# Optimization experiments

Measured on AMD Instinct MI355X. Metric: run time of the kernel, lower is better.

The kernel has to match this reference:

```python
"""Bidirectional hybrid encoder trunk: DEPTH layers, each a single sandwich-normalised mixer sub-layer with two parallel token mixers.

Per layer:
  h = RMSNorm_pre(x)
  one combined input projection h @ W_in, whose columns are split into
    - mixer A (LongNet-style dilated sliding-window softmax attention, bidirectional, centred):
      3 head groups x 4 heads x 128 dims with (window, dilation) = (128,1), (512,4), (2048,16);
      partial rotary (theta 5e5) on the first 32 of 128 head dims; each query attends to
      offsets {-64d..64d step d} (keys gathered by stride via residue classes + banded blocks);
      the 3 group outputs are combined per head/position weighted by their softmax denominators
      (softmax over the groups' log-sum-exp values); then times SiLU(z_A) (width 512)
    - mixer B (GLA: gated linear attention, chunked, low-rank data-dependent decay), 4 heads,
      key dim 128 / value dim 256 per head; one forward scan (inclusive) + one backward scan
      (strictly future) with separate low-rank gate parameters, summed; per-head RMSNorm;
      times SiLU(z_B) (width 1024)
    - per-channel merge-gate logits (2 x D_MODEL) and the rank-16 gate down-projections of GLA
  each branch projected to D_MODEL, merged as sigmoid(g_A)*y_A + sigmoid(g_B)*y_B,
  one output projection, RMSNorm_post, residual add.
Input x: (BATCH, SEQ, D_MODEL) float32. Output: (BATCH, SEQ, D_MODEL).
"""
import jax, jax.numpy as jnp
from jax import lax
import numpy as np

D_MODEL = 1024
BATCH = 8
SEQ = 4096
DEPTH = 2

A_GROUPS = ((128, 1), (512, 4), (2048, 16))
A_HEADS = 4
A_HEAD_DIM = 128
A_WIDTH = A_HEADS * A_HEAD_DIM
ROPE_THETA = 500000.0
ROPE_DIM = A_HEAD_DIM // 4

B_HEADS = 4
B_KEY_DIM = D_MODEL // 2 // B_HEADS
B_VAL_DIM = D_MODEL // B_HEADS
B_KEY_WIDTH = B_HEADS * B_KEY_DIM
B_VAL_WIDTH = B_HEADS * B_VAL_DIM
GATE_RANK = 16
GATE_NORMALIZER = 16.0
GLA_CHUNK = 64

N_BRANCHES = 2
NORM_EPS = 1e-6
NEG_BIG = -1e30

IN_WIDTHS = (
    3 * len(A_GROUPS) * A_WIDTH,
    A_WIDTH,
    B_KEY_WIDTH,
    B_KEY_WIDTH,
    B_VAL_WIDTH,
    B_VAL_WIDTH,
    N_BRANCHES * D_MODEL,
    GATE_RANK,
    GATE_RANK,
)
IN_DIM = sum(IN_WIDTHS)


def rmsnorm(x, w):
    xf = x.astype(jnp.float32)
    y = xf * lax.rsqrt(jnp.mean(xf * xf, axis=-1, keepdims=True) + NORM_EPS)
    return (y * w.astype(jnp.float32)).astype(x.dtype)


def rope_partial(x, pos):
    inv_freq = ROPE_THETA ** (-jnp.arange(0, ROPE_DIM, 2, dtype=jnp.float32) / ROPE_DIM)
    ang = pos.astype(jnp.float32)[:, None] * inv_freq[None, :]
    cos = jnp.cos(ang)[None, :, None, :]
    sin = jnp.sin(ang)[None, :, None, :]
    xr = x[..., :ROPE_DIM].astype(jnp.float32)
    x1, x2 = jnp.split(xr, 2, axis=-1)
    rot = jnp.concatenate([x1 * cos - x2 * sin, x2 * cos + x1 * sin], axis=-1)
    return jnp.concatenate([rot.astype(x.dtype), x[..., ROPE_DIM:]], axis=-1)


def dilated_window_attention(q, k, v, dilation, half_span):
    """Each query i attends to keys i + dilation*m, |m| <= half_span, inside the sequence.
    q, k, v: (B, S, H, Dh). Returns output (B, S, H, Dh) and log-sum-exp (B, S, H) float32.
    Positions are split into `dilation` residue classes (contiguous stride gather); within a class
    the pattern is a band of half-width half_span, swept with banded blocks of size half_span."""
    B, S, H, Dh = q.shape
    L = S // dilation
    blk = half_span
    nb = -(-L // blk)
    Lp = nb * blk

    def to_classes(t):
        return t.reshape(B, L, dilation, H, Dh).transpose(0, 2, 3, 1, 4)

    qc = jnp.pad(to_classes(q), ((0, 0), (0, 0), (0, 0), (0, Lp - L), (0, 0)))
    qc = qc.reshape(B, dilation, H, nb, blk, Dh)

    def key_windows(t):
        tc = jnp.pad(to_classes(t), ((0, 0), (0, 0), (0, 0), (blk, Lp - L + blk), (0, 0)))
        tc = tc.reshape(B, dilation, H, nb + 2, blk, Dh)
        return jnp.concatenate([tc[:, :, :, :-2], tc[:, :, :, 1:-1], tc[:, :, :, 2:]], axis=4)

    kw = key_windows(k)
    vw = key_windows(v)

    s = jnp.einsum('bghnqe,bghnke->bghnqk', qc, kw).astype(jnp.float32) * (Dh ** -0.5)
    n_idx = jnp.arange(nb)[:, None, None]
    tq = n_idx * blk + jnp.arange(blk)[None, :, None]
    tk = (n_idx - 1) * blk + jnp.arange(3 * blk)[None, None, :]
    valid = (jnp.abs(tk - tq) <= half_span) & (tk >= 0) & (tk < L)
    s = jnp.where(valid, s, jnp.float32(NEG_BIG))
    lse = jax.nn.logsumexp(s, axis=-1)
    p = jnp.exp(s - lse[..., None])
    o = jnp.einsum('bghnqk,bghnke->bghnqe', p.astype(v.dtype), vw)

    o = o.reshape(B, dilation, H, Lp, Dh)[:, :, :, :L].transpose(0, 3, 1, 2, 4).reshape(B, S, H, Dh)
    lse = lse.reshape(B, dilation, H, Lp)[:, :, :, :L].transpose(0, 3, 1, 2).reshape(B, S, H)
    return o, lse


def gla_chunked(q, k, v, log_g, strict):
    """Gated linear attention, chunked form (float32).
    q, k, log_g: (B, H, S, dk); v: (B, H, S, dv). State S_t = diag(g_t) S_{t-1} + k_t^T v_t.
    strict=False: o_t = q_t S_t ; strict=True: o_t = q_t S_{t-1}."""
    B, H, S, dk = q.shape
    dv = v.shape[-1]
    C = GLA_CHUNK
    n = S // C
    q = q.reshape(B, H, n, C, dk)
    k = k.reshape(B, H, n, C, dk)
    v = v.reshape(B, H, n, C, dv)
    b = jnp.cumsum(log_g.reshape(B, H, n, C, dk), axis=3)
    q_dec = q * jnp.exp(b)
    k_inv = k * jnp.exp(-b)
    a = jnp.einsum('bhncd,bhnjd->bhncj', q_dec, k_inv)
    mask = jnp.tril(jnp.ones((C, C), dtype=bool), k=-1 if strict else 0)
    o_intra = jnp.einsum('bhncj,bhnje->bhnce', jnp.where(mask, a, 0.0), v)

    b_last = b[:, :, :, -1:, :]
    k_end = k * jnp.exp(b_last - b)
    chunk_decay = jnp.exp(b_last[:, :, :, 0, :])

    def step(state, xs):
        qd, ke, vv, dec = xs
        o = jnp.einsum('bhcd,bhde->bhce', qd, state)
        state = dec[..., None] * state + jnp.einsum('bhcd,bhce->bhde', ke, vv)
        return state, o

    xs = (jnp.moveaxis(q_dec, 2, 0), jnp.moveaxis(k_end, 2, 0),
          jnp.moveaxis(v, 2, 0), jnp.moveaxis(chunk_decay, 2, 0))
    _, o_inter = lax.scan(step, jnp.zeros((B, H, dk, dv), jnp.float32), xs)
    o = o_intra + jnp.moveaxis(o_inter, 0, 2)
    return o.reshape(B, H, S, dv)


def gla_gate(lr, w_up, b_up):
    logits = (jnp.einsum('bsr,rk->bsk', lr, w_up) + b_up).astype(jnp.float32)
    g = jax.nn.log_sigmoid(logits) / GATE_NORMALIZER
    Bsz, S, _ = g.shape
    return g.reshape(Bsz, S, B_HEADS, B_KEY_DIM).transpose(0, 2, 1, 3)


def hybrid_layer(x, pos, norm_pre, w_in, gate_up_fwd, gate_bias_fwd, gate_up_bwd, gate_bias_bwd,
                 gla_out_norm, w_branch_a, w_branch_b, w_out, norm_post):
    Bsz, S, _ = x.shape
    h = rmsnorm(x, norm_pre)
    proj = jnp.einsum('bsd,de->bse', h, w_in)
    splits = [int(c) for c in np.cumsum(IN_WIDTHS)[:-1]]
    a_qkv, z_a, qb, kb, vb, z_b, merge_logits, lr_f, lr_b = jnp.split(proj, splits, axis=-1)

    outs, lses = [], []
    a_qkv = a_qkv.reshape(Bsz, S, len(A_GROUPS), 3, A_HEADS, A_HEAD_DIM)
    for gi, (window, dilation) in enumerate(A_GROUPS):
        qg = rope_partial(a_qkv[:, :, gi, 0], pos)
        kg = rope_partial(a_qkv[:, :, gi, 1], pos)
        vg = a_qkv[:, :, gi, 2]
        o_g, lse_g = dilated_window_attention(qg, kg, vg, dilation, window // (2 * dilation))
        outs.append(o_g)
        lses.append(lse_g)
    w_groups = jax.nn.softmax(jnp.stack(lses, axis=0), axis=0)
    o_a = jnp.sum(w_groups[..., None] * jnp.stack(outs, axis=0).astype(jnp.float32), axis=0)
    y_a = o_a.reshape(Bsz, S, A_WIDTH).astype(x.dtype) * jax.nn.silu(z_a)

    def heads(t, d):
        return t.reshape(Bsz, S, B_HEADS, d).transpose(0, 2, 1, 3).astype(jnp.float32)
    q_gla = heads(qb, B_KEY_DIM) * (B_KEY_DIM ** -0.5)
    k_gla = heads(kb, B_KEY_DIM)
    v_gla = heads(vb, B_VAL_DIM)
    g_f = gla_gate(lr_f, gate_up_fwd, gate_bias_fwd)
    g_b = gla_gate(lr_b, gate_up_bwd, gate_bias_bwd)
    o_f = gla_chunked(q_gla, k_gla, v_gla, g_f, strict=False)
    flip = lambda t: jnp.flip(t, axis=2)
    o_bw = flip(gla_chunked(flip(q_gla), flip(k_gla), flip(v_gla), flip(g_b), strict=True))
    o_b = o_f + o_bw
    o_b = o_b * lax.rsqrt(jnp.mean(o_b * o_b, axis=-1, keepdims=True) + NORM_EPS) * gla_out_norm.astype(jnp.float32)
    y_b = o_b.transpose(0, 2, 1, 3).reshape(Bsz, S, B_VAL_WIDTH).astype(x.dtype) * jax.nn.silu(z_b)

    gate_a, gate_b = jnp.split(jax.nn.sigmoid(merge_logits), N_BRANCHES, axis=-1)
    merged = (gate_a * jnp.einsum('bse,ed->bsd', y_a, w_branch_a)
              + gate_b * jnp.einsum('bse,ed->bsd', y_b, w_branch_b))
    out = jnp.einsum('bsd,de->bse', merged, w_out)
    return x + rmsnorm(out, norm_post)


def setup_inputs(seed: int = 0) -> dict:
    key = jax.random.key(seed)
    ks = jax.random.split(key, 13)
    f32 = jnp.float32
    nrm = lambda k, shape, scale: jax.random.normal(k, shape, f32) * scale
    return {
        "x": nrm(ks[0], (BATCH, SEQ, D_MODEL), 1.0),
        "norm_pre": 1.0 + nrm(ks[1], (DEPTH, D_MODEL), 0.02),
        "w_in": nrm(ks[2], (DEPTH, D_MODEL, IN_DIM), D_MODEL ** -0.5),
        "gate_up_fwd": nrm(ks[3], (DEPTH, GATE_RANK, B_KEY_WIDTH), GATE_RANK ** -0.5),
        "gate_bias_fwd": nrm(ks[4], (DEPTH, B_KEY_WIDTH), 0.02),
        "gate_up_bwd": nrm(ks[5], (DEPTH, GATE_RANK, B_KEY_WIDTH), GATE_RANK ** -0.5),
        "gate_bias_bwd": nrm(ks[6], (DEPTH, B_KEY_WIDTH), 0.02),
        "gla_out_norm": 1.0 + nrm(ks[7], (DEPTH, B_VAL_DIM), 0.02),
        "w_branch_a": nrm(ks[8], (DEPTH, A_WIDTH, D_MODEL), A_WIDTH ** -0.5),
        "w_branch_b": nrm(ks[9], (DEPTH, B_VAL_WIDTH, D_MODEL), B_VAL_WIDTH ** -0.5),
        "w_out": nrm(ks[10], (DEPTH, D_MODEL, D_MODEL), D_MODEL ** -0.5),
        "norm_post": 1.0 + nrm(ks[11], (DEPTH, D_MODEL), 0.02),
    }


def reference(x, norm_pre, w_in, gate_up_fwd, gate_bias_fwd, gate_up_bwd, gate_bias_bwd,
              gla_out_norm, w_branch_a, w_branch_b, w_out, norm_post):
    pos = jnp.arange(x.shape[1], dtype=jnp.int32)
    for l in range(DEPTH):
        x = hybrid_layer(x, pos, norm_pre[l], w_in[l], gate_up_fwd[l], gate_bias_fwd[l],
                         gate_up_bwd[l], gate_bias_bwd[l], gla_out_norm[l], w_branch_a[l],
                         w_branch_b[l], w_out[l], norm_post[l])
    return x
```

## Files before the change

kernel.hip:

```cpp
#include <hip/hip_runtime.h>
#include <cstdio>
#include <cstdint>
__device__ __forceinline__ int fresh_lane() { int l; asm volatile("v_mbcnt_lo_u32_b32 %0, -1, 0\n\tv_mbcnt_hi_u32_b32 %0, -1, %0" : "=v"(l)); return l; }
namespace pg8 {
#define PG8_LAS __attribute__((address_space(3)))
typedef unsigned short bf16_t;
typedef short bf16x8 __attribute__((ext_vector_type(8)));
typedef float f32x4 __attribute__((ext_vector_type(4)));
typedef unsigned u32x4 __attribute__((ext_vector_type(4)));
constexpr int BM = 256, BK = 64, HALF = 128, HTB = HALF * BK * 2  , STAGE_BYTES = 8 * HTB, NXCD = 8, WGM = 8;

__host__ __device__ __forceinline__ int lds_byte(int r, int c) { const int st = (r >> 4) * 2 + (c >> 5), rr = r & 15, cc = c & 31, ob = rr * 64 + cc * 2; return st * 1024 + (ob ^ (((ob >> 9) & 1) << 5)); }
__host__ __device__ __forceinline__ void stage_rc(int b, int& R, int& C) { const int st = b / 1024, sb = b % 1024, swz = sb ^ (((sb >> 9) & 1) << 5); R = (st >> 1) * 16 + swz / 64; C = (st & 1) * 32 + (swz % 64) / 2; }
__host__ __device__ __forceinline__ int perm32(int rho) { const int n = rho >> 4, i = rho & 15; return 8 * (i >> 2) + 4 * n + (i & 3); }

struct Unit { int pm, pn; };
struct Gemm { const bf16_t* A; const bf16_t* Bt; int M, N, K; };

struct StaticOrder {
    int nM, nN, nwg, G, c;
    __host__ __device__ void init(int M, int N, int G_, int c_) { nM = M / BM; nN = N / BM; nwg = nM * nN; G = G_; c = c_; }
    __host__ __device__ bool next(int i, Unit& u) const {
        const long L = (long)i * G + c; if (L >= nwg) return false;
        int wgid = (int)L; { const int q = nwg / NXCD, r = nwg % NXCD, xcd = wgid % NXCD, off = wgid / NXCD; wgid = (xcd < r ? xcd * (q + 1) : r * (q + 1) + (xcd - r) * q) + off; }
        const int nig = WGM * nN, gid = wgid / nig, fm = gid * WGM, gsz = (nM - fm) < WGM ? (nM - fm) : WGM;
        u.pm = fm + ((wgid % nig) % gsz); u.pn = (wgid % nig) / gsz; return true;
    }
    __device__ __forceinline__ void a_ready(const Unit&) const {}
    __device__ __forceinline__ void done(const Unit&) const {}
};


__device__ __forceinline__ unsigned cvt_pk_bf16(float lo, float hi) { unsigned r; asm volatile("v_cvt_pk_bf16_f32 %0, %1, %2" : "=v"(r) : "v"(lo), "v"(hi)); return r; }
template <class Epi, class Sched, bool ALIGN_EPI = false, bool SP2 = false>
__device__ __forceinline__ void gemm_phase(PG8_LAS unsigned char* lds, const Gemm g, const Sched& S, const Epi& E, int wave_id) {
    const int lane = fresh_lane(), wid = wave_id, tid = wid * 64 + lane, wr = wid >> 2, wc = wid & 3, fr = lane & 15, fq = lane >> 4;
    const int K = g.K, nt = K / BK;
    unsigned voffA[2], voffB[2];
#pragma unroll
    for (int i = 0; i < 2; ++i) { int R, C; stage_rc(tid * 16 + i * 8192, R, C); const int Rb = Epi::PERM ? ((R & ~31) + perm32(R & 31)) : R;
        voffA[i] = (unsigned)(R * K + C) * 2u; voffB[i] = (unsigned)(Rb * K + C) * 2u; }
    const size_t kstep = (size_t)(BK * 2);
    const size_t hstep = (size_t)HALF * K * 2;
    const size_t tstep = 2 * hstep;
    const unsigned ldsw = (unsigned)wid * 1024u;
    const int aoff = lds_byte(wr * 64 + fr, fq * 8), boff = lds_byte(wc * 32 + fr, fq * 8);
#define PG8_SA(b, h) (((b) * 2 + (h)) * HTB)
#define PG8_SB(b, h) ((4 + (b) * 2 + (h)) * HTB)
#define PG8_STAGE(bufoff, gbase, voff) do { _Pragma("unroll") for (int _i = 0; _i < 2; ++_i) \
        __builtin_amdgcn_global_load_lds((const unsigned*)((const char*)(gbase) + (voff)[_i]), (PG8_LAS unsigned*)(lds + (bufoff) + ldsw + _i * 8192), 16, 0, 0); } while (0)
#define PG8_LDA(dst, b, h) do { _Pragma("unroll") for (int m = 0; m < 4; ++m) _Pragma("unroll") for (int k = 0; k < 2; ++k) dst[m][k] = *(const PG8_LAS bf16x8*)(lds + PG8_SA(b, h) + aoff + m * 2048 + k * 1024); } while (0)
#define PG8_LDB(dst, b, h) do { _Pragma("unroll") for (int n = 0; n < 2; ++n) _Pragma("unroll") for (int k = 0; k < 2; ++k) dst[n][k] = *(const PG8_LAS bf16x8*)(lds + PG8_SB(b, h) + boff + n * 2048 + k * 1024); } while (0)
#define PG8_MMA(ai, bj, At, Bt) do { __builtin_amdgcn_s_setprio(1); _Pragma("unroll") for (int m = 0; m < 4; ++m) _Pragma("unroll") for (int n = 0; n < 2; ++n) _Pragma("unroll") for (int k = 0; k < 2; ++k) \
        acc[ai][bj][m][n] = __builtin_amdgcn_mfma_f32_16x16x32_bf16(Bt[n][k], At[m][k], acc[ai][bj][m][n], 0, 0, 0); __builtin_amdgcn_s_setprio(0); } while (0)
#define PG8_WAIT_V(n) asm volatile("s_waitcnt vmcnt(" #n ")" ::: "memory")
#define PG8_WAIT_L(n) asm volatile("s_waitcnt lgkmcnt(" #n ")" ::: "memory")
#define PG8_BAR __builtin_amdgcn_s_barrier()
#define PG8_SCHED __builtin_amdgcn_sched_barrier(0)
    Unit cur, nxt; int ui = 0;
    if (!S.next(0, cur)) return;
    f32x4 acc[2][2][4][2];
#pragma unroll
    for (int a = 0; a < 2; ++a)
#pragma unroll
        for (int b = 0; b < 2; ++b)
#pragma unroll
            for (int m = 0; m < 4; ++m)
#pragma unroll
                for (int n = 0; n < 2; ++n) acc[a][b][m][n] = (f32x4){0.f, 0.f, 0.f, 0.f};
    bf16x8 At[4][2], B0[2][2], B1[2][2];
    const char* cA = (const char*)g.A + (size_t)cur.pm * tstep; const char* cB = (const char*)g.Bt + (size_t)cur.pn * tstep;
    S.a_ready(cur);
    if constexpr (SP2) {
        PG8_STAGE(PG8_SB(0, 0), cB, voffB); PG8_STAGE(PG8_SB(0, 1), cB + hstep, voffB); PG8_STAGE(PG8_SA(0, 0), cA, voffA); PG8_STAGE(PG8_SA(0, 1), cA + hstep, voffA);
        if (wr == 1) PG8_BAR;
        PG8_WAIT_V(2); PG8_BAR;
        PG8_STAGE(PG8_SB(1, 0), cB + kstep, voffB); PG8_STAGE(PG8_SA(1, 0), cA + kstep, voffA); PG8_STAGE(PG8_SB(1, 1), cB + hstep + kstep, voffB);
        PG8_WAIT_V(6); PG8_BAR;
    } else {
        PG8_STAGE(PG8_SB(0, 0), cB, voffB); PG8_STAGE(PG8_SA(0, 0), cA, voffA); PG8_STAGE(PG8_SB(0, 1), cB + hstep, voffB); PG8_STAGE(PG8_SA(0, 1), cA + hstep, voffA);
        if (wr == 1) PG8_BAR;
        PG8_WAIT_V(4); PG8_BAR;
        PG8_STAGE(PG8_SB(1, 0), cB + kstep, voffB); PG8_STAGE(PG8_SA(1, 0), cA + kstep, voffA); PG8_STAGE(PG8_SB(1, 1), cB + hstep + kstep, voffB);
        PG8_WAIT_V(6); PG8_BAR;
    }
    for (;;) {
        const bool has_next = S.next(ui + 1, nxt);
        const char* nA = has_next ? (const char*)g.A + (size_t)nxt.pm * tstep : cA; const char* nB = has_next ? (const char*)g.Bt + (size_t)nxt.pn * tstep : cB;
        for (int t = 0; t < nt; t += 2) {
            if constexpr (Epi::MIDT > 0) { if (t == Epi::MIDT) E.mid(acc, cur, wr, wc, fr, fq); }
            const bool last = (t == nt - 2);
            const char* a1 = cA + (size_t)(t + 1) * kstep;
            const char* a2 = last ? nA : cA + (size_t)(t + 2) * kstep; const char* b2 = last ? nB : cB + (size_t)(t + 2) * kstep;
            const char* a3 = a2 + kstep; const char* b3 = b2 + kstep;
            if (last && has_next) S.a_ready(nxt);
            if constexpr (SP2) {
            PG8_LDB(B0, 0, 0); PG8_LDB(B1, 0, 1); PG8_SCHED; PG8_LDA(At, 0, 0); PG8_STAGE(PG8_SA(1, 1), a1 + hstep, voffA);
            PG8_WAIT_V(8); PG8_WAIT_L(0); PG8_BAR; PG8_MMA(0, 0, At, B0); PG8_MMA(0, 1, At, B1); PG8_BAR; PG8_SCHED;
            PG8_LDA(At, 0, 1); PG8_STAGE(PG8_SB(0, 0), b2, voffB); PG8_STAGE(PG8_SB(0, 1), b2 + hstep, voffB); PG8_STAGE(PG8_SA(0, 0), a2, voffA);
            PG8_WAIT_V(8); PG8_WAIT_L(0); PG8_BAR; PG8_MMA(1, 0, At, B0); PG8_MMA(1, 1, At, B1); PG8_BAR; PG8_SCHED;
            PG8_LDB(B0, 1, 0); PG8_LDB(B1, 1, 1); PG8_SCHED; PG8_LDA(At, 1, 0); PG8_STAGE(PG8_SA(0, 1), a2 + hstep, voffA);
            PG8_WAIT_V(8); PG8_WAIT_L(0); PG8_BAR; PG8_MMA(0, 0, At, B0); PG8_MMA(0, 1, At, B1); PG8_BAR; PG8_SCHED;
            PG8_LDA(At, 1, 1); PG8_STAGE(PG8_SB(1, 0), b3, voffB); PG8_STAGE(PG8_SB(1, 1), b3 + hstep, voffB); PG8_STAGE(PG8_SA(1, 0), a3, voffA);
            PG8_WAIT_V(8); PG8_WAIT_L(0); PG8_BAR; PG8_MMA(1, 0, At, B0); PG8_MMA(1, 1, At, B1); PG8_BAR; PG8_SCHED;
            } else {
            PG8_LDB(B0, 0, 0); PG8_SCHED; PG8_LDA(At, 0, 0); PG8_STAGE(PG8_SA(1, 1), a1 + hstep, voffA);
            PG8_WAIT_L(8); PG8_BAR; PG8_WAIT_L(0); PG8_MMA(0, 0, At, B0); PG8_BAR; PG8_SCHED;
            PG8_LDB(B1, 0, 1); PG8_STAGE(PG8_SB(0, 0), b2, voffB);
            PG8_BAR; PG8_WAIT_L(0); PG8_MMA(0, 1, At, B1); PG8_BAR;
            PG8_LDA(At, 0, 1); PG8_STAGE(PG8_SA(0, 0), a2, voffA);
            PG8_BAR; PG8_WAIT_L(0); PG8_MMA(1, 0, At, B0); PG8_BAR; PG8_SCHED;
            PG8_STAGE(PG8_SB(0, 1), b2 + hstep, voffB);
            PG8_WAIT_V(6); PG8_BAR; PG8_MMA(1, 1, At, B1); PG8_BAR;
            PG8_LDB(B0, 1, 0); PG8_SCHED; PG8_LDA(At, 1, 0); PG8_STAGE(PG8_SA(0, 1), a2 + hstep, voffA);
            PG8_WAIT_L(8); PG8_BAR; PG8_WAIT_L(0); PG8_MMA(0, 0, At, B0); PG8_BAR; PG8_SCHED;
            PG8_LDB(B1, 1, 1); PG8_STAGE(PG8_SB(1, 0), b3, voffB);
            PG8_BAR; PG8_WAIT_L(0); PG8_MMA(0, 1, At, B1); PG8_BAR;
            PG8_LDA(At, 1, 1); PG8_STAGE(PG8_SA(1, 0), a3, voffA);
            PG8_BAR; PG8_WAIT_L(0); PG8_MMA(1, 0, At, B0); PG8_BAR; PG8_SCHED;
            PG8_STAGE(PG8_SB(1, 1), b3 + hstep, voffB);
            PG8_WAIT_V(6); PG8_BAR; PG8_MMA(1, 1, At, B1); PG8_BAR;
            }
        }
        if constexpr (ALIGN_EPI) { if (wr == 0) PG8_BAR; }
        if constexpr (!Epi::AFTER_DRAIN) { E(acc, cur, wr, wc, fr, fq); S.done(cur); }
        if (!has_next) break;
#pragma unroll
        for (int a = 0; a < 2; ++a)
#pragma unroll
            for (int b = 0; b < 2; ++b)
#pragma unroll
                for (int m = 0; m < 4; ++m)
#pragma unroll
                    for (int n = 0; n < 2; ++n) acc[a][b][m][n] = (f32x4){0.f, 0.f, 0.f, 0.f};
        cur = nxt; cA = nA; cB = nB; ++ui;
        if constexpr (ALIGN_EPI) { if (wr == 1) PG8_BAR; }
    }
    PG8_WAIT_V(0);
    if constexpr (!ALIGN_EPI) { if (wr == 0) PG8_BAR; }
    PG8_BAR;
    if constexpr (Epi::AFTER_DRAIN) { E.fused(acc, cur, wr, wc, fr, fq, lds, wid, lane); S.done(cur); }
#undef PG8_SA
#undef PG8_SB
#undef PG8_STAGE
#undef PG8_LDA
#undef PG8_LDB
#undef PG8_MMA
#undef PG8_WAIT_V
#undef PG8_WAIT_L
#undef PG8_BAR
#undef PG8_SCHED
}
}

#define LAS __attribute__((address_space(3)))
typedef unsigned short bf16_t;
typedef short bf16x8 __attribute__((ext_vector_type(8)));
typedef short s16x4 __attribute__((ext_vector_type(4)));
typedef float f32x4 __attribute__((ext_vector_type(4)));
typedef float f32x2 __attribute__((ext_vector_type(2)));
typedef unsigned u32x4 __attribute__((ext_vector_type(4)));
typedef unsigned u32x2 __attribute__((ext_vector_type(2)));

constexpr int NWAVES = 8, NTHR = 512;
constexpr int T = 32768, DM = 1024, SEQ = 4096, NB = 8;
constexpr int IN_DIM = 10272;
constexpr int NWIN_TILES = 41, NWIN = NWIN_TILES * 256;
constexpr float NORM_EPS = 1e-6f;
constexpr float QSCALE = 0.08838834764831845f;

constexpr size_t MiB = 1u << 20;
constexpr size_t WS_CTL = 0;
constexpr size_t WS_WIN = 1 * MiB;
constexpr size_t WIN_BYTES = (size_t)NWIN * 1024 * 2;
constexpr size_t WS_WA = 42 * MiB;
constexpr size_t WS_WB = 44 * MiB;
constexpr size_t WS_WO = 48 * MiB;
constexpr size_t WS_ROPEC = 52 * MiB, WS_ROPES = WS_ROPEC + 256 * 1024;
constexpr size_t WS_LSE = 53 * MiB;
constexpr size_t WS_LR = 55 * MiB;
constexpr size_t WS_ROWSS = 59 * MiB;
constexpr size_t WS_H = 62 * MiB;
constexpr size_t WS_X = 126 * MiB;
constexpr size_t X_QO = WS_X + 0 * MiB, X_KA = WS_X + 96 * MiB, X_VA = WS_X + 192 * MiB, X_ZA = WS_X + 288 * MiB;
constexpr size_t X_GQ = WS_X + 96 * MiB, X_GK = WS_X + 128 * MiB, X_GVL = WS_X + 160 * MiB, X_GVH = WS_X + 352 * MiB, X_BF = WS_X + 0 * MiB, X_BB = WS_X + 32 * MiB;
constexpr size_t X_OF = WS_X + 192 * MiB, X_OB = WS_X + 288 * MiB;
constexpr int OF_LD = 1536, OF_C0 = 512;
constexpr size_t X_ZB = WS_X + 0 * MiB, X_GA = WS_X + 64 * MiB, X_GB = WS_X + 128 * MiB, X_OUT = WS_X + 0 * MiB;
constexpr size_t WS_END = WS_X + 384 * MiB;

constexpr int LDS_BYTES = 147456;

__device__ __forceinline__ float bf2f(unsigned v) { return __uint_as_float(v << 16); }
__device__ __forceinline__ float bflo(unsigned w) { return __uint_as_float(w << 16); }
__device__ __forceinline__ float bfhi(unsigned w) { return __uint_as_float(w & 0xffff0000u); }
typedef __bf16 bf16x2_t __attribute__((ext_vector_type(2)));
__device__ __forceinline__ unsigned pk2(float lo, float hi) { f32x2 v = {lo, hi}; bf16x2_t b = __builtin_convertvector(v, bf16x2_t); return __builtin_bit_cast(unsigned, b); }
template <int M> __device__ __forceinline__ float xsum(float v) {
    if constexpr (M < 32) return v + __builtin_bit_cast(float, __builtin_amdgcn_ds_swizzle(__builtin_bit_cast(int, v), (M << 10) | 0x1F));
    else { const unsigned u = __builtin_bit_cast(unsigned, v); auto r = __builtin_amdgcn_permlane32_swap(u, u, false, false); return __builtin_bit_cast(float, r[0]) + __builtin_bit_cast(float, r[1]); }
}
template <int M> __device__ __forceinline__ float xmax(float v) {
    if constexpr (M < 32) return fmaxf(v, __builtin_bit_cast(float, __builtin_amdgcn_ds_swizzle(__builtin_bit_cast(int, v), (M << 10) | 0x1F)));
    else { const unsigned u = __builtin_bit_cast(unsigned, v); auto r = __builtin_amdgcn_permlane32_swap(u, u, false, false); return fmaxf(__builtin_bit_cast(float, r[0]), __builtin_bit_cast(float, r[1])); }
}
__device__ __forceinline__ float wave_sum(float v) { v += __shfl_xor(v, 1); v += __shfl_xor(v, 2); v += __shfl_xor(v, 4); v += __shfl_xor(v, 8); v += __shfl_xor(v, 16); v += __shfl_xor(v, 32); return v; }
__device__ __forceinline__ float sigmoidf_(float x) { return __builtin_amdgcn_rcpf(1.0f + __builtin_amdgcn_exp2f(-1.4426950408889634f * x)); }
__device__ __forceinline__ float siluf_(float x) { return x * sigmoidf_(x); }

struct EpiProj {
    static constexpr bool PERM = true, AFTER_DRAIN = false; static constexpr int MIDT = 0;
    int tau0; unsigned char* ws; const float* ropec; const float* ropes;
    __device__ __forceinline__ void operator()(const f32x4 (&acc)[2][2][4][2], const pg8::Unit& u, int wr, int wc, int fr, int fq) const {
        const int tau = tau0 + u.pn;
        int mode = 0, ldc = 512, colt = 0, dsh = 0; bf16_t* base = nullptr;
        if (tau < 18) { const int g = tau / 6, t = (tau % 6) >> 1, half = tau & 1; colt = half * 256; dsh = 2 * g;
                        base = (bf16_t*)(ws + (t == 0 ? X_QO : (t == 1 ? X_KA : X_VA)) + (size_t)g * 32 * MiB); mode = t < 2 ? 3 : 0; }
        else if (tau < 20) { base = (bf16_t*)(ws + X_ZA); colt = (tau - 18) * 256; }
        else if (tau < 22) { base = (bf16_t*)(ws + X_GQ); colt = (tau - 20) * 256; }
        else if (tau < 24) { base = (bf16_t*)(ws + X_GK); colt = (tau - 22) * 256; }
        else if (tau < 28) { base = (bf16_t*)(ws + (tau < 26 ? X_GVL : X_GVH)); colt = ((tau - 24) & 1) * 256; }
        else if (tau == 28) { mode = 4; }
        else if (tau < 33) { base = (bf16_t*)(ws + X_ZB); ldc = 1024; colt = (tau - 29) * 256; }
        else { mode = 5; }
        const int row0 = u.pm * 256 + wr * 64 + fr;
        if (mode == 5) {
            bf16_t* Rb = (bf16_t*)(ws + X_GA); bf16_t* Gb = (bf16_t*)(ws + X_GB); const int tix = ((wr * 4 + wc) * 4 + fq) * 16 + fr;
#pragma unroll
            for (int ai = 0; ai < 2; ++ai)
#pragma unroll
                for (int m = 0; m < 4; ++m) { const size_t off = ((((size_t)u.pm * 8 + (tau - 33)) * 8 + (ai * 4 + m)) * 512 + tix) * 8;
                    float r[8], g[8];
#pragma unroll
                    for (int j = 0; j < 8; ++j) { const float av = acc[ai][0][m][j >> 2][j & 3], bv = acc[ai][1][m][j >> 2][j & 3];
                        const float ea = __builtin_amdgcn_exp2f(-1.4426950408889634f * av), eb = fminf(__builtin_amdgcn_exp2f(-1.4426950408889634f * bv), 1e30f);
                        r[j] = (1.0f + eb) * __builtin_amdgcn_rcpf(1.0f + ea); g[j] = __builtin_amdgcn_rcpf(1.0f + eb); }
                    u32x4 wr_, wg_; wr_.x = pk2(r[0], r[1]); wr_.y = pk2(r[2], r[3]); wr_.z = pk2(r[4], r[5]); wr_.w = pk2(r[6], r[7]);
                    wg_.x = pk2(g[0], g[1]); wg_.y = pk2(g[2], g[3]); wg_.z = pk2(g[4], g[5]); wg_.w = pk2(g[6], g[7]);
                    __builtin_nontemporal_store(wr_, (u32x4*)(Rb + off)); __builtin_nontemporal_store(wg_, (u32x4*)(Gb + off)); }
            return;
        }
        if (mode == 4) {
            if (wc == 0) { float* LR = (float*)(ws + WS_LR);
#pragma unroll
                for (int ai = 0; ai < 2; ++ai)
#pragma unroll
                    for (int m = 0; m < 4; ++m) { float* rp = LR + (size_t)(row0 + ai * 128 + m * 16) * 32 + 8 * fq;
                        *(f32x4*)(rp) = acc[ai][0][m][0]; *(f32x4*)(rp + 4) = acc[ai][0][m][1]; } }
            return;
        }
        const int col0 = colt + wc * 32 + 8 * fq;
#pragma unroll
        for (int ai = 0; ai < 2; ++ai) {
            float csv[4], snv[4];
            if (mode == 3) { const float invr = __builtin_amdgcn_exp2f(-(float)(4 * wc + fq) * (18.931568569324174f / 16.0f)) * 0.15915494309189535f;
#pragma unroll
                for (int m = 0; m < 4; ++m) { const float pos = (float)((row0 + ai * 128 + m * 16) & (SEQ - 1)); const float xr = __builtin_amdgcn_fractf(pos * invr); csv[m] = __builtin_amdgcn_cosf(xr); snv[m] = __builtin_amdgcn_sinf(xr); } }
#pragma unroll
            for (int m = 0; m < 4; ++m) { const int row = row0 + ai * 128 + m * 16;
                const int srow = (row & ~(SEQ - 1)) | (((row & ((1 << dsh) - 1)) << (12 - dsh)) | ((row & (SEQ - 1)) >> dsh));
                bf16_t* rowp = base + (size_t)srow * ldc + col0;
                const float cs = csv[m], sn = snv[m];
#pragma unroll
                for (int bj = 0; bj < 2; ++bj) { f32x4 v0 = acc[ai][bj][m][0], v1 = acc[ai][bj][m][1];
                    if (mode == 1) {
#pragma unroll
                        for (int j = 0; j < 4; ++j) { v0[j] = v0[j] * sigmoidf_(v0[j]); v1[j] = v1[j] * sigmoidf_(v1[j]); } }
                    else if (mode == 2) {
#pragma unroll
                        for (int j = 0; j < 4; ++j) { v0[j] = sigmoidf_(v0[j]); v1[j] = sigmoidf_(v1[j]); } }
                    else if (mode == 3) { const float a0 = v0[0], a1 = v0[1]; v0[0] = a0 * cs - a1 * sn; v0[1] = a1 * cs + a0 * sn; }
                    u32x4 w; w.x = pk2(v0[0], v0[1]); w.y = pk2(v0[2], v0[3]); w.z = pk2(v1[0], v1[1]); w.w = pk2(v1[2], v1[3]);
                    __builtin_nontemporal_store(w, (u32x4*)(rowp + bj * 128)); } } }
    }
};
struct EpiMerge {
    static constexpr bool PERM = true, AFTER_DRAIN = false; static constexpr int MIDT = 8;
    const bf16_t* GA; const bf16_t* GB; bf16_t* O;
    __device__ __forceinline__ void mid(f32x4 (&acc)[2][2][4][2], const pg8::Unit& u, int wr, int wc, int fr, int fq) const {
        int row0 = u.pm * 256 + wr * 64 + fr; const int col0 = u.pn * 256 + wc * 32 + 8 * fq; int tix = ((wr * 4 + wc) * 4 + fq) * 16 + fr;
#pragma unroll
        for (int ai = 0; ai < 2; ++ai) {
            asm volatile("" : "+v"(row0), "+v"(tix));
            u32x4 g[4][2];
#pragma unroll
            for (int m = 0; m < 4; ++m)
#pragma unroll
                for (int bj = 0; bj < 2; ++bj) g[m][bj] = *(const u32x4*)((const unsigned char*)GA + (unsigned)((((u.pm * 8 + (2 * u.pn + bj)) * 8 + (ai * 4 + m)) * 512 + tix) * 16));
#pragma unroll
            for (int m = 0; m < 4; ++m)
#pragma unroll
                for (int bj = 0; bj < 2; ++bj) { const u32x4 a = g[m][bj]; f32x4& v0 = acc[ai][bj][m][0]; f32x4& v1 = acc[ai][bj][m][1];
                    v0[0] *= bflo(a.x); v0[1] *= bfhi(a.x); v0[2] *= bflo(a.y); v0[3] *= bfhi(a.y); v1[0] *= bflo(a.z); v1[1] *= bfhi(a.z); v1[2] *= bflo(a.w); v1[3] *= bfhi(a.w); }
            asm volatile("" ::: "memory"); }
    }
    __device__ __forceinline__ void operator()(const f32x4 (&acc)[2][2][4][2], const pg8::Unit& u, int wr, int wc, int fr, int fq) const {
        int row0 = u.pm * 256 + wr * 64 + fr; const int col0 = u.pn * 256 + wc * 32 + 8 * fq; int tix = ((wr * 4 + wc) * 4 + fq) * 16 + fr;
#pragma unroll
        for (int ai = 0; ai < 2; ++ai) {
            asm volatile("" : "+v"(row0), "+v"(tix));
            u32x4 g[4][2];
#pragma unroll
            for (int m = 0; m < 4; ++m)
#pragma unroll
                for (int bj = 0; bj < 2; ++bj) g[m][bj] = *(const u32x4*)((const unsigned char*)GB + (unsigned)((((u.pm * 8 + (2 * u.pn + bj)) * 8 + (ai * 4 + m)) * 512 + tix) * 16));
#pragma unroll
            for (int m = 0; m < 4; ++m) { const size_t off = (size_t)(row0 + ai * 128 + m * 16) * 1024 + col0;
#pragma unroll
                for (int bj = 0; bj < 2; ++bj) { const u32x4 gg = g[m][bj]; const f32x4 v0 = acc[ai][bj][m][0], v1 = acc[ai][bj][m][1];
                    u32x4 w; w.x = pk2(v0[0] * bflo(gg.x), v0[1] * bfhi(gg.x)); w.y = pk2(v0[2] * bflo(gg.y), v0[3] * bfhi(gg.y)); w.z = pk2(v1[0] * bflo(gg.z), v1[1] * bfhi(gg.z)); w.w = pk2(v1[2] * bflo(gg.w), v1[3] * bfhi(gg.w));
                    *(u32x4*)(O + off + bj * 128) = w; } }
            asm volatile("" ::: "memory"); }
    }
};
struct EpiOut {
    static constexpr bool PERM = true, AFTER_DRAIN = false; static constexpr int MIDT = 0;
    bf16_t* O; float* rowss;
    __device__ __forceinline__ void operator()(const f32x4 (&acc)[2][2][4][2], const pg8::Unit& u, int wr, int wc, int fr, int fq) const {
        const int row0 = u.pm * 256 + wr * 64 + fr, col0 = u.pn * 256 + wc * 32 + 8 * fq;
#pragma unroll
        for (int ai = 0; ai < 2; ++ai)
#pragma unroll
            for (int m = 0; m < 4; ++m) { const int row = row0 + ai * 128 + m * 16; const size_t off = (size_t)row * 1024 + col0; float s = 0.f;
#pragma unroll
                for (int bj = 0; bj < 2; ++bj) { const f32x4 v0 = acc[ai][bj][m][0], v1 = acc[ai][bj][m][1];
                    s += (v0[0] * v0[0] + v0[1] * v0[1]) + (v0[2] * v0[2] + v0[3] * v0[3]) + (v1[0] * v1[0] + v1[1] * v1[1]) + (v1[2] * v1[2] + v1[3] * v1[3]);
                    u32x4 w; w.x = pk2(v0[0], v0[1]); w.y = pk2(v0[2], v0[3]); w.z = pk2(v1[0], v1[1]); w.w = pk2(v1[2], v1[3]);
                    *(u32x4*)(O + off + bj * 128) = w; }
                s += __shfl_xor(s, 16); s += __shfl_xor(s, 32);
                if (fq == 0) rowss[(size_t)row * 16 + u.pn * 4 + wc] = s; }
    }
};

struct Args { const float* in[12]; float* out; unsigned char* ws; int ph_lo, ph_hi; };

struct Frame { LAS unsigned char* lds; int tid, lane, wave, G, bid; };

__device__ __forceinline__ int win_src(int np, float& sc) {
    sc = 1.f; const int tau = np >> 8, c = np & 255;
    if (tau < 18) { const int g = np / 1536, rem = np % 1536, t = rem / 512, hc = rem % 512, h = hc >> 7, d = hc & 127;
        int ds = d; if (t < 2) { const int grp = d >> 3, e = d & 7; ds = e < 2 ? e * 16 + grp : 32 + grp * 6 + (e - 2); }
        if (t == 0) sc = QSCALE;
        return g * 1536 + t * 512 + h * 128 + ds; }
    if (tau < 20) return 4608 + (np - 18 * 256);
    if (tau < 22) { sc = QSCALE; return 5120 + (np - 20 * 256); }
    if (tau < 24) return 5632 + (np - 22 * 256);
    if (tau < 28) return 6144 + (np - 24 * 256);
    if (tau == 28) return c < 32 ? 10240 + c : -1;
    if (tau < 33) return 7168 + (np - 29 * 256);
    { const int i = tau - 33; return c < 128 ? 8192 + 128 * i + c : 9216 + 128 * i + (c - 128); }
}
template <bool IS_WIN> __device__ __forceinline__ void transpose_item(const float* W, int K, int Nsrc, int Ndst, bf16_t* WT, LAS float* scr, int item, int lane, int ldd = 0, int koff = 0) {
    if (ldd == 0) ldd = K;
    const int nblk = Ndst / 32, kb = item / nblk, nb = item % nblk, k0 = 64 * kb, n0 = 32 * nb;
    const int np = n0 + (lane & 31); float sc = 1.f; int src = np; if (IS_WIN) src = win_src(np, sc);
#pragma unroll 8
    for (int i = 0; i < 32; ++i) { const int kk = 2 * i + (lane >> 5); float v = 0.f; if (src >= 0) v = W[(size_t)(k0 + kk) * Nsrc + src] * sc; scr[kk * 33 + (lane & 31)] = v; }
    asm volatile("s_waitcnt lgkmcnt(0)" ::: "memory");
    const int c = lane & 7;
#pragma unroll
    for (int j = 0; j < 4; ++j) { const int n = (lane >> 3) + 8 * j; const LAS float* s = scr + (8 * c) * 33 + n;
        u32x4 o; o.x = pk2(s[0 * 33], s[1 * 33]); o.y = pk2(s[2 * 33], s[3 * 33]); o.z = pk2(s[4 * 33], s[5 * 33]); o.w = pk2(s[6 * 33], s[7 * 33]);
        *(u32x4*)(WT + (size_t)(n0 + n) * ldd + koff + k0 + 8 * c) = o; }
    asm volatile("s_waitcnt lgkmcnt(0)" ::: "memory");
}
__device__ __forceinline__ void phase_prologue(const Frame& F, const Args& a) {
    LAS float* scr = (LAS float*)(F.lds + F.wave * 16384);
    const int gw = F.bid * NWAVES + F.wave, NGW = F.G * NWAVES;
    constexpr int I_WIN = 16 * (NWIN / 32), I_WA = 8 * 32, I_WB = 16 * 32, I_WO = 16 * 32, I_L = I_WIN + I_WA + I_WB + I_WO;
    for (int it = gw; it < 2 * I_L; it += NGW) {
        const int l = it / I_L; int r = it % I_L;
        if (r < I_WIN) { transpose_item<true>(a.in[2] + (size_t)l * 1024 * IN_DIM, 1024, IN_DIM, NWIN, (bf16_t*)(a.ws + WS_WIN + l * WIN_BYTES), scr, r, F.lane); continue; } r -= I_WIN;
        if (r < I_WA) { transpose_item<false>(a.in[8] + (size_t)l * 512 * 1024, 512, 1024, 1024, (bf16_t*)(a.ws + WS_WA + l * 3 * MiB), scr, r, F.lane, 1536, 0); continue; } r -= I_WA;
        if (r < I_WB) { transpose_item<false>(a.in[9] + (size_t)l * 1024 * 1024, 1024, 1024, 1024, (bf16_t*)(a.ws + WS_WA + l * 3 * MiB), scr, r, F.lane, 1536, 512); continue; } r -= I_WB;
        transpose_item<false>(a.in[10] + (size_t)l * 1024 * 1024, 1024, 1024, 1024, (bf16_t*)(a.ws + WS_WO + l * 2 * MiB), scr, r, F.lane);
    }
    float* rc = (float*)(a.ws + WS_ROPEC); float* rs = (float*)(a.ws + WS_ROPES);
    for (int e = F.bid * NTHR + F.tid; e < SEQ * 16; e += F.G * NTHR) { const int pos = e >> 4, i = e & 15;
        const float inv = (float)pow(500000.0, -(double)(2 * i) / 32.0); const float ang = (float)pos * inv;
        rc[e] = (float)cos((double)ang); rs[e] = (float)sin((double)ang); }
}

__device__ __forceinline__ void phase_prep(const Frame& F, const Args& a, int mode, const float* xprev, float* xout, const float* wpost, const float* wpre) {
    const int gw = F.bid * NWAVES + F.wave, NGW = F.G * NWAVES;
    const bf16_t* OUT = (const bf16_t*)(a.ws + X_OUT); const float* rowss = (const float*)(a.ws + WS_ROWSS); bf16_t* H = (bf16_t*)(a.ws + WS_H);
    f32x4 wpo[4], wpr[4];
#pragma unroll
    for (int j = 0; j < 4; ++j) { wpo[j] = (mode != 0) ? *((const f32x4*)wpost + F.lane + 64 * j) : (f32x4){0.f, 0.f, 0.f, 0.f}; wpr[j] = (mode != 2) ? *((const f32x4*)wpre + F.lane + 64 * j) : (f32x4){0.f, 0.f, 0.f, 0.f}; }
    for (int row0 = gw; row0 < T; row0 += 2 * NGW) {
        f32x4 v[2][4]; u32x2 ov[2][4]; float ssv[2];
#pragma unroll
        for (int rr = 0; rr < 2; ++rr) { const int row = row0 + rr * NGW; const f32x4* xr = (const f32x4*)(xprev + (size_t)row * DM) + F.lane;
#pragma unroll
            for (int j = 0; j < 4; ++j) v[rr][j] = __builtin_nontemporal_load(xr + 64 * j);
            if (mode != 0) { ssv[rr] = rowss[(size_t)row * 16 + (F.lane & 15)]; const u32x2* orow = (const u32x2*)(OUT + (size_t)row * DM) + F.lane;
#pragma unroll
                for (int j = 0; j < 4; ++j) ov[rr][j] = __builtin_nontemporal_load(orow + 64 * j); } }
#pragma unroll
        for (int rr = 0; rr < 2; ++rr) { const int row = row0 + rr * NGW;
            if (mode != 0) {
                float ss = ssv[rr];
                ss += __shfl_xor(ss, 1); ss += __shfl_xor(ss, 2); ss += __shfl_xor(ss, 4); ss += __shfl_xor(ss, 8);
                const float rstd = __builtin_amdgcn_rsqf(ss * (1.0f / DM) + NORM_EPS);
#pragma unroll
                for (int j = 0; j < 4; ++j) { const u32x2 o = ov[rr][j]; const f32x4 w = wpo[j];
                    v[rr][j][0] += bflo(o.x) * rstd * w[0]; v[rr][j][1] += bfhi(o.x) * rstd * w[1]; v[rr][j][2] += bflo(o.y) * rstd * w[2]; v[rr][j][3] += bfhi(o.y) * rstd * w[3]; }
                f32x4* xo = (f32x4*)(xout + (size_t)row * DM) + F.lane;
#pragma unroll
                for (int j = 0; j < 4; ++j) __builtin_nontemporal_store(v[rr][j], xo + 64 * j);
            }
            if (mode != 2) {
                float s = 0.f;
#pragma unroll
                for (int j = 0; j < 4; ++j) s += (v[rr][j][0] * v[rr][j][0] + v[rr][j][1] * v[rr][j][1]) + (v[rr][j][2] * v[rr][j][2] + v[rr][j][3] * v[rr][j][3]);
                const float rstd = __builtin_amdgcn_rsqf(wave_sum(s) * (1.0f / DM) + NORM_EPS);
                u32x2* ho = (u32x2*)(H + (size_t)row * DM) + F.lane;
#pragma unroll
                for (int j = 0; j < 4; ++j) { const f32x4 w = wpr[j]; u32x2 o;
                    o.x = pk2(v[rr][j][0] * rstd * w[0], v[rr][j][1] * rstd * w[1]); o.y = pk2(v[rr][j][2] * rstd * w[2], v[rr][j][3] * rstd * w[3]); ho[64 * j] = o; }
            }
        }
    }
}

#define LDS_BARRIER() do { asm volatile("s_waitcnt lgkmcnt(0)" ::: "memory"); __builtin_amdgcn_s_barrier(); asm volatile("" ::: "memory"); } while (0)
constexpr int GP_Q = 0, GP_K = 65536, GP_LR = 131072;
__device__ __forceinline__ void phase_gla_pre(const Frame& F, const Args& a, int layer) {
    const int tid = F.tid, dir = tid >> 8, c2 = (tid & 255) * 2;
    LAS unsigned char* lds = F.lds;
    const float* LR = (const float*)(a.ws + WS_LR);
    bf16_t* GQ = (bf16_t*)(a.ws + X_GQ); bf16_t* GK = (bf16_t*)(a.ws + X_GK);
    bf16_t* QDo = dir ? GQ : (bf16_t*)(a.ws + X_BF); bf16_t* KIo = dir ? GK : (bf16_t*)(a.ws + X_BB);
    float* DEC = (float*)(a.ws + WS_ROWSS);
    const float* Wup = (dir ? a.in[5] : a.in[3]) + (size_t)layer * 16 * 512; const float* bias = (dir ? a.in[6] : a.in[4]) + (size_t)layer * 512;
    f32x2 w[16];
#pragma unroll
    for (int i = 0; i < 16; ++i) w[i] = *(const f32x2*)(Wup + i * 512 + c2);
    const f32x2 bz = *(const f32x2*)(bias + c2);
    for (int item = F.bid; item < NB * 64; item += F.G) {
        const size_t tok0 = (size_t)item * 64;
        __syncthreads();
#pragma unroll
        for (int i = 0; i < 8; ++i) { const int c = tid + 512 * i, r = c >> 6, ch = c & 63;
            *(LAS u32x4*)(lds + GP_Q + r * 1024 + ch * 16) = __builtin_nontemporal_load((const u32x4*)(GQ + (tok0 + r) * 512 + ch * 8));
            *(LAS u32x4*)(lds + GP_K + r * 1024 + ch * 16) = __builtin_nontemporal_load((const u32x4*)(GK + (tok0 + r) * 512 + ch * 8)); }
        *(LAS f32x4*)(lds + GP_LR + 16 * tid) = *(const f32x4*)(LR + tok0 * 32 + 4 * tid);
        __syncthreads();
        f32x2 accum = {0.f, 0.f};
#pragma unroll 4
        for (int s0 = 0; s0 < 64; ++s0) { const int t = dir ? 63 - s0 : s0;
            const LAS f32x4* lr4 = (const LAS f32x4*)(lds + GP_LR + t * 128 + dir * 64);
            f32x2 xa = bz, xb = {0.f, 0.f}, xc = {0.f, 0.f}, xd = {0.f, 0.f};
            { const f32x4 l0 = lr4[0], l1 = lr4[1], l2 = lr4[2], l3 = lr4[3];
              xa += w[0] * l0[0]; xb += w[4] * l1[0]; xc += w[8] * l2[0]; xd += w[12] * l3[0];
              xa += w[1] * l0[1]; xb += w[5] * l1[1]; xc += w[9] * l2[1]; xd += w[13] * l3[1];
              xa += w[2] * l0[2]; xb += w[6] * l1[2]; xc += w[10] * l2[2]; xd += w[14] * l3[2];
              xa += w[3] * l0[3]; xb += w[7] * l1[3]; xc += w[11] * l2[3]; xd += w[15] * l3[3]; }
            const f32x2 x = (xa + xb) + (xc + xd);
            const float ls0 = fminf(x[0], 0.f) - 0.6931471805599453f * __builtin_amdgcn_logf(1.0f + __builtin_amdgcn_exp2f(-1.4426950408889634f * fabsf(x[0])));
            const float ls1 = fminf(x[1], 0.f) - 0.6931471805599453f * __builtin_amdgcn_logf(1.0f + __builtin_amdgcn_exp2f(-1.4426950408889634f * fabsf(x[1])));
            accum[0] += ls0 * (1.0f / 16.0f); accum[1] += ls1 * (1.0f / 16.0f);
            const float e0 = __builtin_amdgcn_exp2f(1.4426950408889634f * accum[0]), e1 = __builtin_amdgcn_exp2f(1.4426950408889634f * accum[1]);
            const float i0 = __builtin_amdgcn_rcpf(e0), i1 = __builtin_amdgcn_rcpf(e1);
            const unsigned qw = *(const LAS unsigned*)(lds + GP_Q + t * 1024 + c2 * 2), kw = *(const LAS unsigned*)(lds + GP_K + t * 1024 + c2 * 2);
            *(unsigned*)(QDo + (tok0 + t) * 512 + c2) = pk2(bflo(qw) * e0, bfhi(qw) * e1);
            *(unsigned*)(KIo + (tok0 + t) * 512 + c2) = pk2(bflo(kw) * i0, bfhi(kw) * i1);
        }
        *(f32x2*)(DEC + ((size_t)dir * NB * 64 + item) * 512 + c2) = (f32x2){__builtin_amdgcn_exp2f(1.4426950408889634f * accum[0]), __builtin_amdgcn_exp2f(1.4426950408889634f * accum[1])};
    }
}

constexpr int GS_STR = 272, GS_KSTR = 288, GS_VSTR = 160;
constexpr int GS_QD = 0, GS_KI = 64 * GS_STR, GS_V = GS_KI + 64 * GS_KSTR, GS_DEC = GS_V + 64 * GS_VSTR, GS_BUF = GS_DEC + 512;
constexpr int GS_ST = 2 * GS_BUF, GS_STB = 64 * GS_STR;
__device__ __forceinline__ s16x4 trread(const LAS unsigned char* p) { return __builtin_bit_cast(s16x4, __builtin_amdgcn_ds_read_tr16_b64_v4i16((LAS s16x4*)p)); }
__device__ __forceinline__ bf16x8 cat8(s16x4 lo, s16x4 hi) { return (bf16x8){lo[0], lo[1], lo[2], lo[3], hi[0], hi[1], hi[2], hi[3]}; }
__device__ __forceinline__ bf16x8 pack8(const f32x4& a, const f32x4& b) { u32x4 w; w.x = pk2(a[0], a[1]); w.y = pk2(a[2], a[3]); w.z = pk2(b[0], b[1]); w.w = pk2(b[2], b[3]); return __builtin_bit_cast(bf16x8, w); }

#define GS_LANE_VARS() const int lane = lane0, fr = lane & 15, fq = lane >> 4; (void)fr; (void)fq
#define GS_LOAD_CHUNK(ch) do { const int ch_ = (ch); const unsigned char* q_ = qdb + (size_t)ch_ * 65536 + lqk; const unsigned char* k_ = kib + (size_t)ch_ * 65536 + lqk; const unsigned char* v_ = gvb + (size_t)ch_ * 65536 + lv; \
        pq[0] = *(const u32x4*)(q_); pq[1] = *(const u32x4*)(q_ + 128); pq[2] = *(const u32x4*)(q_ + 8192); pq[3] = *(const u32x4*)(q_ + 8192 + 128); \
        pk[0] = *(const u32x4*)(k_); pk[1] = *(const u32x4*)(k_ + 128); pk[2] = *(const u32x4*)(k_ + 8192); pk[3] = *(const u32x4*)(k_ + 8192 + 128); \
        pv[0] = __builtin_nontemporal_load((const u32x4*)(v_)); pv[1] = __builtin_nontemporal_load((const u32x4*)(v_ + 8192)); \
        if (lane < 32) pdec = *(const float*)(decb + (size_t)ch_ * 2048 + (32 * sw + lane) * 4); } while (0)
#define GS_STAGE(bufi) do { LAS unsigned char* nl_ = F.lds + (bufi) * GS_BUF; LAS unsigned char* p_ = nl_ + GS_QD + ra * GS_STR + ci; LAS unsigned char* k2_ = nl_ + GS_KI + ra * GS_KSTR + ci; LAS unsigned char* v2_ = nl_ + GS_V + ra * GS_VSTR + ci; \
        *(LAS u32x4*)(p_) = pq[0]; *(LAS u32x4*)(p_ + 128) = pq[1]; *(LAS u32x4*)(p_ + 8 * GS_STR) = pq[2]; *(LAS u32x4*)(p_ + 8 * GS_STR + 128) = pq[3]; \
        *(LAS u32x4*)(k2_) = pk[0]; *(LAS u32x4*)(k2_ + 128) = pk[1]; *(LAS u32x4*)(k2_ + 8 * GS_KSTR) = pk[2]; *(LAS u32x4*)(k2_ + 8 * GS_KSTR + 128) = pk[3]; \
        *(LAS u32x4*)(v2_) = pv[0]; *(LAS u32x4*)(v2_ + 8 * GS_VSTR) = pv[1]; if (lane < 32) *(LAS float*)(nl_ + GS_DEC + (32 * sw + lane) * 4) = pdec; } while (0)
#define GS_STAGE_VARS() const int ra = 16 * sw + (lane >> 3), ci = (lane & 7) * 16; const unsigned lqk = (unsigned)(ra * 1024 + ci), lv = lqk

__device__ __forceinline__ void phase_gla_scan(const Frame& F, const Args& a) {
    const int lane0 = F.lane, wid = F.wave;
    for (int u = F.bid; u < 256; u += F.G) {
        const int slot = u >> 3, dvq = slot & 3, grp = (u & 7) * 8 + (slot >> 2), dir = grp & 1, h = (grp >> 1) & 3, b = grp >> 3;
        const unsigned char* qdb = a.ws + (dir ? X_GQ : X_BF) + ((size_t)b * SEQ * 512 + h * 128) * 2; const unsigned char* kib = a.ws + (dir ? X_GK : X_BB) + ((size_t)b * SEQ * 512 + h * 128) * 2;
        const unsigned char* gvb = a.ws + (h < 2 ? X_GVL : X_GVH) + ((size_t)b * SEQ * 512 + (h & 1) * 256 + dvq * 64) * 2;
        const unsigned char* decb = a.ws + WS_ROWSS + (((size_t)dir * NB * 64 + (size_t)b * 64) * 512 + h * 128) * 4;
        const int OLD = dir ? 1024 : OF_LD;
        unsigned char* ob = a.ws + (dir ? X_OB : X_OF) + ((size_t)b * SEQ * OLD + (dir ? 0 : OF_C0) + h * 256 + dvq * 64) * 2;
        __syncthreads();
        {   GS_LANE_VARS(); const int tid = wid * 64 + lane;
            LAS unsigned char* p = F.lds + GS_ST + (tid >> 3) * GS_STR + (tid & 7) * 16; *(LAS u32x4*)p = (u32x4){0u, 0u, 0u, 0u}; *(LAS u32x4*)(p + 128) = (u32x4){0u, 0u, 0u, 0u}; }
        if (wid < 4) {
            const int cb = wid;
            const int sA = dir ? 1 : 0, sB = 1 - sA;
            const bool both = dir ? (cb <= 1) : (cb >= 2);
            float mk[2][4];
            {   GS_LANE_VARS(); const int sD = both ? sB : sA, c = 16 * cb + fr;
#pragma unroll
                for (int jj = 0; jj < 2; ++jj)
#pragma unroll
                    for (int r = 0; r < 4; ++r) { const int j = 32 * sD + 16 * jj + 4 * fq + r; mk[jj][r] = (dir ? (j > c) : (j <= c)) ? 1.f : 0.f; } }
            u32x2 ow[4] = {{0u, 0u}, {0u, 0u}, {0u, 0u}, {0u, 0u}}; unsigned char* oc = ob;
            __syncthreads();
            for (int step = 0; step < 64; ++step) {
                GS_LANE_VARS();
                const int chunk = dir ? 63 - step : step;
                const LAS unsigned char* lds = F.lds + (step & 1) * GS_BUF;
                const LAS unsigned char* stR = F.lds + GS_ST + (step & 1) * GS_STB;
                bf16x8 qb[4], stf[4][4], kaA[2][4], kaB[2][4], viA[4], viB[4];
#pragma unroll
                for (int ks = 0; ks < 4; ++ks) qb[ks] = *(const LAS bf16x8*)(lds + GS_QD + (16 * cb + fr) * GS_STR + (32 * ks + 8 * fq) * 2);
#pragma unroll
                for (int jj = 0; jj < 2; ++jj)
#pragma unroll
                    for (int ks = 0; ks < 4; ++ks) kaA[jj][ks] = *(const LAS bf16x8*)(lds + GS_KI + (32 * sA + 16 * jj + fr) * GS_KSTR + (32 * ks + 8 * fq) * 2);
                if (both) {
#pragma unroll
                    for (int jj = 0; jj < 2; ++jj)
#pragma unroll
                        for (int ks = 0; ks < 4; ++ks) kaB[jj][ks] = *(const LAS bf16x8*)(lds + GS_KI + (32 * sB + 16 * jj + fr) * GS_KSTR + (32 * ks + 8 * fq) * 2);
                }
#pragma unroll
                for (int t = 0; t < 4; ++t)
#pragma unroll
                    for (int ks = 0; ks < 4; ++ks) stf[t][ks] = *(const LAS bf16x8*)(stR + (16 * t + fr) * GS_STR + (32 * ks + 8 * fq) * 2);
                const LAS unsigned char* vb = lds + GS_V + (4 * fq + (fr >> 2)) * GS_VSTR + (4 * (fr & 3)) * 2;
#pragma unroll
                for (int t = 0; t < 4; ++t) viA[t] = cat8(trread(vb + (32 * sA) * GS_VSTR + 32 * t), trread(vb + (32 * sA + 16) * GS_VSTR + 32 * t));
                if (both) {
#pragma unroll
                    for (int t = 0; t < 4; ++t) viB[t] = cat8(trread(vb + (32 * sB) * GS_VSTR + 32 * t), trread(vb + (32 * sB + 16) * GS_VSTR + 32 * t));
                }
                if (step > 0) { const unsigned lo = (unsigned)((16 * cb + fr) * OLD + 4 * fq) * 2u;
#pragma unroll
                    for (int t = 0; t < 4; ++t) __builtin_nontemporal_store(ow[t], (u32x2*)(oc + lo + 32 * t)); }
                f32x4 atA[2] = {(f32x4){0.f, 0.f, 0.f, 0.f}, (f32x4){0.f, 0.f, 0.f, 0.f}}, atB[2] = {(f32x4){0.f, 0.f, 0.f, 0.f}, (f32x4){0.f, 0.f, 0.f, 0.f}};
#pragma unroll
                for (int ks = 0; ks < 4; ++ks)
#pragma unroll
                    for (int jj = 0; jj < 2; ++jj) atA[jj] = __builtin_amdgcn_mfma_f32_16x16x32_bf16(kaA[jj][ks], qb[ks], atA[jj], 0, 0, 0);
                if (both) {
#pragma unroll
                    for (int ks = 0; ks < 4; ++ks)
#pragma unroll
                        for (int jj = 0; jj < 2; ++jj) atB[jj] = __builtin_amdgcn_mfma_f32_16x16x32_bf16(kaB[jj][ks], qb[ks], atB[jj], 0, 0, 0);
                }
                f32x4 oT[4];
#pragma unroll
                for (int t = 0; t < 4; ++t) oT[t] = (f32x4){0.f, 0.f, 0.f, 0.f};
#pragma unroll
                for (int ks = 0; ks < 4; ++ks)
#pragma unroll
                    for (int t = 0; t < 4; ++t) oT[t] = __builtin_amdgcn_mfma_f32_16x16x32_bf16(stf[t][ks], qb[ks], oT[t], 0, 0, 0);
                if (both) {
#pragma unroll
                    for (int jj = 0; jj < 2; ++jj)
#pragma unroll
                        for (int r = 0; r < 4; ++r) atB[jj][r] *= mk[jj][r];
                    const bf16x8 pfA = pack8(atA[0], atA[1]), pfB = pack8(atB[0], atB[1]);
#pragma unroll
                    for (int t = 0; t < 4; ++t) oT[t] = __builtin_amdgcn_mfma_f32_16x16x32_bf16(viA[t], pfA, oT[t], 0, 0, 0);
#pragma unroll
                    for (int t = 0; t < 4; ++t) oT[t] = __builtin_amdgcn_mfma_f32_16x16x32_bf16(viB[t], pfB, oT[t], 0, 0, 0);
                } else {
#pragma unroll
                    for (int jj = 0; jj < 2; ++jj)
#pragma unroll
                        for (int r = 0; r < 4; ++r) atA[jj][r] *= mk[jj][r];
                    const bf16x8 pfA = pack8(atA[0], atA[1]);
#pragma unroll
                    for (int t = 0; t < 4; ++t) oT[t] = __builtin_amdgcn_mfma_f32_16x16x32_bf16(viA[t], pfA, oT[t], 0, 0, 0);
                }
#pragma unroll
                for (int t = 0; t < 4; ++t) { ow[t].x = pk2(oT[t][0], oT[t][1]); ow[t].y = pk2(oT[t][2], oT[t][3]); }
                oc = ob + (size_t)chunk * 64 * OLD * 2;
                LDS_BARRIER();
            }
            {   GS_LANE_VARS(); const unsigned lo = (unsigned)((16 * cb + fr) * OLD + 4 * fq) * 2u;
#pragma unroll
                for (int t = 0; t < 4; ++t) *(u32x2*)(oc + lo + 32 * t) = ow[t]; }
        } else {
            const int sw = wid - 4;
            u32x4 pq[4], pk[4], pv[2]; float pdec = 0.f;
            {   GS_LANE_VARS(); GS_STAGE_VARS(); GS_LOAD_CHUNK(dir ? 63 : 0); GS_STAGE(0); GS_LOAD_CHUNK(dir ? 62 : 1); }
            f32x4 S[2][4];
#pragma unroll
            for (int d = 0; d < 2; ++d)
#pragma unroll
                for (int t = 0; t < 4; ++t) S[d][t] = (f32x4){0.f, 0.f, 0.f, 0.f};
            __syncthreads();
            for (int step = 0; step < 64; ++step) {
                GS_LANE_VARS();
                const LAS unsigned char* lds = F.lds + (step & 1) * GS_BUF;
                LAS unsigned char* stW = F.lds + GS_ST + ((step + 1) & 1) * GS_STB;
                bf16x8 kef[2][2], vi[4][2];
                const LAS unsigned char* vb = lds + GS_V + (4 * fq + (fr >> 2)) * GS_VSTR + (4 * (fr & 3)) * 2;
#pragma unroll
                for (int t = 0; t < 4; ++t) { vi[t][0] = cat8(trread(vb + 32 * t), trread(vb + 16 * GS_VSTR + 32 * t)); vi[t][1] = cat8(trread(vb + 32 * GS_VSTR + 32 * t), trread(vb + 48 * GS_VSTR + 32 * t)); }
#pragma unroll
                for (int d = 0; d < 2; ++d) { const LAS unsigned char* kb = lds + GS_KI + (4 * fq + (fr >> 2)) * GS_KSTR + (32 * sw + 16 * d + 4 * (fr & 3)) * 2;
                    kef[d][0] = cat8(trread(kb), trread(kb + 16 * GS_KSTR)); kef[d][1] = cat8(trread(kb + 32 * GS_KSTR), trread(kb + 48 * GS_KSTR)); }
                f32x4 dcv[2];
#pragma unroll
                for (int d = 0; d < 2; ++d) dcv[d] = *(const LAS f32x4*)(lds + GS_DEC + (32 * sw + 16 * d + 4 * fq) * 4);
#pragma unroll
                for (int sidx = 0; sidx < 2; ++sidx)
#pragma unroll
                    for (int d = 0; d < 2; ++d)
#pragma unroll
                        for (int t = 0; t < 4; ++t) S[d][t] = __builtin_amdgcn_mfma_f32_16x16x32_bf16(kef[d][sidx], vi[t][sidx], S[d][t], 0, 0, 0);
#pragma unroll
                for (int d = 0; d < 2; ++d)
#pragma unroll
                    for (int t = 0; t < 4; ++t) { S[d][t] = S[d][t] * dcv[d]; u32x2 w; w.x = pk2(S[d][t][0], S[d][t][1]); w.y = pk2(S[d][t][2], S[d][t][3]);
                        *(LAS u32x2*)(stW + (16 * t + fr) * GS_STR + (32 * sw + 16 * d + 4 * fq) * 2) = w; }
                {   GS_STAGE_VARS();
                    if (step < 63) GS_STAGE((step + 1) & 1);
                    if (step < 62) GS_LOAD_CHUNK(dir ? 61 - step : step + 2); }
                LDS_BARRIER();
            }
        }
    }
}

__device__ __forceinline__ void phase_comb_b(const Frame& F, const Args& a, int layer) {
    const int gw = F.bid * NWAVES + F.wave, NGW = F.G * NWAVES;
    bf16_t* OF = (bf16_t*)(a.ws + X_OF); const bf16_t* OB = (const bf16_t*)(a.ws + X_OB); const bf16_t* ZB = (const bf16_t*)(a.ws + X_ZB);
    const float* wn = a.in[7] + (size_t)layer * 256 + 8 * (F.lane & 31);
    const f32x4 w0 = *(const f32x4*)wn, w1 = *(const f32x4*)(wn + 4);
    for (int tok0 = gw; tok0 < T; tok0 += 2 * NGW) {
        u32x4 f[4], bq[4], z[4];
#pragma unroll
        for (int q = 0; q < 4; ++q) { const int tok = tok0 + (q >> 1) * NGW, hh = q & 1; const size_t off = (size_t)tok * 1024 + hh * 512 + 8 * F.lane, offf = (size_t)tok * OF_LD + OF_C0 + hh * 512 + 8 * F.lane;
            f[q] = __builtin_nontemporal_load((const u32x4*)(OF + offf)); bq[q] = __builtin_nontemporal_load((const u32x4*)(OB + off)); z[q] = __builtin_nontemporal_load((const u32x4*)(ZB + off)); }
#pragma unroll
        for (int q = 0; q < 4; ++q) { const int tok = tok0 + (q >> 1) * NGW, hh = q & 1; const size_t offf = (size_t)tok * OF_LD + OF_C0 + hh * 512 + 8 * F.lane;
            float o[8];
            o[0] = bflo(f[q].x) + bflo(bq[q].x); o[1] = bfhi(f[q].x) + bfhi(bq[q].x); o[2] = bflo(f[q].y) + bflo(bq[q].y); o[3] = bfhi(f[q].y) + bfhi(bq[q].y);
            o[4] = bflo(f[q].z) + bflo(bq[q].z); o[5] = bfhi(f[q].z) + bfhi(bq[q].z); o[6] = bflo(f[q].w) + bflo(bq[q].w); o[7] = bfhi(f[q].w) + bfhi(bq[q].w);
            float ss = (o[0] * o[0] + o[1] * o[1]) + (o[2] * o[2] + o[3] * o[3]) + (o[4] * o[4] + o[5] * o[5]) + (o[6] * o[6] + o[7] * o[7]);
            ss += __shfl_xor(ss, 1); ss += __shfl_xor(ss, 2); ss += __shfl_xor(ss, 4); ss += __shfl_xor(ss, 8); ss += __shfl_xor(ss, 16);
            const float rstd = __builtin_amdgcn_rsqf(ss * (1.0f / 256.0f) + NORM_EPS);
            u32x4 y;
            y.x = pk2(o[0] * rstd * w0[0] * siluf_(bflo(z[q].x)), o[1] * rstd * w0[1] * siluf_(bfhi(z[q].x))); y.y = pk2(o[2] * rstd * w0[2] * siluf_(bflo(z[q].y)), o[3] * rstd * w0[3] * siluf_(bfhi(z[q].y)));
            y.z = pk2(o[4] * rstd * w1[0] * siluf_(bflo(z[q].z)), o[5] * rstd * w1[1] * siluf_(bfhi(z[q].z))); y.w = pk2(o[6] * rstd * w1[2] * siluf_(bflo(z[q].w)), o[7] * rstd * w1[3] * siluf_(bfhi(z[q].w)));
            *(u32x4*)(OF + offf) = y; }
    }
}

__device__ __forceinline__ void phase_comb_a(const Frame& F, const Args& a, int ch0, int nch) {
    const float* LSE = (const float*)(a.ws + WS_LSE); const bf16_t* ZA = (const bf16_t*)(a.ws + X_ZA); bf16_t* YA = (bf16_t*)(a.ws + X_OF);
    const int head = F.lane >> 4;
    for (int ch = ch0; ch < ch0 + nch; ++ch) {
#pragma unroll 1
        for (int trip = 0; trip < 2; ++trip) {
            const int tokb = ch * 32 + F.wave + 16 * trip;
            float l0[2], l1[2], l2[2]; u32x4 a0[2], a1[2], a2[2], z[2];
#pragma unroll
            for (int rr = 0; rr < 2; ++rr) { const int tok = tokb + 8 * rr; const size_t off = (size_t)tok * 512 + 8 * F.lane;
                const int sq = tok & (SEQ - 1), bb = tok & ~(SEQ - 1); const int t1 = bb | ((sq & 3) << 10) | (sq >> 2), t2 = bb | ((sq & 15) << 8) | (sq >> 4);
                const size_t off1 = (size_t)t1 * 512 + 8 * F.lane, off2 = (size_t)t2 * 512 + 8 * F.lane;
                l0[rr] = LSE[(size_t)tok * 4 + head]; l1[rr] = LSE[(size_t)T * 4 + (size_t)t1 * 4 + head]; l2[rr] = LSE[(size_t)2 * T * 4 + (size_t)t2 * 4 + head];
                a0[rr] = __builtin_nontemporal_load((const u32x4*)((const bf16_t*)(a.ws + X_QO) + off)); a1[rr] = __builtin_nontemporal_load((const u32x4*)((const bf16_t*)(a.ws + X_QO + 32 * MiB) + off1)); a2[rr] = __builtin_nontemporal_load((const u32x4*)((const bf16_t*)(a.ws + X_QO + 64 * MiB) + off2));
                z[rr] = __builtin_nontemporal_load((const u32x4*)(ZA + off)); }
#pragma unroll
            for (int rr = 0; rr < 2; ++rr) { const int tok = tokb + 8 * rr;
                const float mx = fmaxf(l0[rr], fmaxf(l1[rr], l2[rr]));
                float w0 = __builtin_amdgcn_exp2f(1.4426950408889634f * (l0[rr] - mx)), w1 = __builtin_amdgcn_exp2f(1.4426950408889634f * (l1[rr] - mx)), w2 = __builtin_amdgcn_exp2f(1.4426950408889634f * (l2[rr] - mx));
                const float inv = __builtin_amdgcn_rcpf(w0 + w1 + w2); w0 *= inv; w1 *= inv; w2 *= inv;
                const u32x4 p = a0[rr], q = a1[rr], r = a2[rr], zz = z[rr];
                u32x4 y;
                y.x = pk2((w0 * bflo(p.x) + w1 * bflo(q.x) + w2 * bflo(r.x)) * siluf_(bflo(zz.x)), (w0 * bfhi(p.x) + w1 * bfhi(q.x) + w2 * bfhi(r.x)) * siluf_(bfhi(zz.x)));
                y.y = pk2((w0 * bflo(p.y) + w1 * bflo(q.y) + w2 * bflo(r.y)) * siluf_(bflo(zz.y)), (w0 * bfhi(p.y) + w1 * bfhi(q.y) + w2 * bfhi(r.y)) * siluf_(bfhi(zz.y)));
                y.z = pk2((w0 * bflo(p.z) + w1 * bflo(q.z) + w2 * bflo(r.z)) * siluf_(bflo(zz.z)), (w0 * bfhi(p.z) + w1 * bfhi(q.z) + w2 * bfhi(r.z)) * siluf_(bfhi(zz.z)));
                y.w = pk2((w0 * bflo(p.w) + w1 * bflo(q.w) + w2 * bflo(r.w)) * siluf_(bflo(zz.w)), (w0 * bfhi(p.w) + w1 * bfhi(q.w) + w2 * bfhi(r.w)) * siluf_(bfhi(zz.w)));
                *(u32x4*)(YA + (size_t)tok * OF_LD + 8 * F.lane) = y; }
        }
    }
}

constexpr int AT_STR = 272, AT_VSTR = 288, AT_K = 0, AT_V = 256 * AT_STR;
__device__ __forceinline__ void phase_attn(const Frame& F, const Args& a, unsigned* qctr) {
    const int tid = F.tid, lane = F.lane, wid = F.wave, fr = lane & 15, fq = lane >> 4;
    LAS unsigned char* lds = F.lds;
    constexpr int NU = 3072, NRUN = NU / 4;
    u32x4 pk[8], pv[8];
    auto geom = [&](int ug, int& g, int& d, int& L, int& r, int& jj, int& h, int& b) { g = ug >> 10; const int u = ug & 1023; d = (g == 0) ? 1 : (g == 1 ? 4 : 16); L = SEQ / d; const int upc = L / 128;
        const int cls = u & 31; r = cls / upc; jj = cls % upc; h = (u >> 5) & 3; b = u >> 7; };
    auto prefetch = [&](int ug, bool reuse) {
        int g, d, L, r, jj, h, b; geom(ug, g, d, L, r, jj, h, b);
        const bf16_t* KA = (const bf16_t*)(a.ws + X_KA + (size_t)g * 32 * MiB); const bf16_t* VA = (const bf16_t*)(a.ws + X_VA + (size_t)g * 32 * MiB);
        const int tk0 = 128 * jj - 64; const size_t tokb = (size_t)b * SEQ + (size_t)r * L;
        if (!reuse) {
#pragma unroll
            for (int i = 0; i < 4; ++i) { const int c = tid + 512 * i, row = c >> 4, ch = c & 15, tk = tk0 + row; const int tkc = tk < 0 ? 0 : (tk >= L ? L - 1 : tk);
                const size_t go = (tokb + (size_t)tkc) * 512 + h * 128 + ch * 8; pk[i] = *(const u32x4*)(KA + go); pv[i] = *(const u32x4*)(VA + go); } }
#pragma unroll
        for (int i = 4; i < 8; ++i) { const int c = tid + 512 * i, row = c >> 4, ch = c & 15, tk = tk0 + row; const int tkc = tk < 0 ? 0 : (tk >= L ? L - 1 : tk);
            const size_t go = (tokb + (size_t)tkc) * 512 + h * 128 + ch * 8; pk[i] = *(const u32x4*)(KA + go); pv[i] = *(const u32x4*)(VA + go); }
    };
    volatile LAS unsigned* qslot = (volatile LAS unsigned*)(F.lds + LDS_BYTES - 256 + 64);
    int R = F.bid;
    if (R < NRUN) prefetch(4 * R, false);
    while (R < NRUN) {
      int Rn = NRUN;
#pragma unroll 1
      for (int k = 0; k < 4; ++k) {
        const int ug = 4 * R + k;
        int g, d, L, r, jj, h, b; geom(ug, g, d, L, r, jj, h, b);
        const bool reuse = (k > 0) && (jj > 0);
        bf16_t* QO = (bf16_t*)(a.ws + X_QO + (size_t)g * 32 * MiB); float* LSEg = (float*)(a.ws + WS_LSE) + (size_t)g * T * 4;
        const int t0 = 128 * jj, tk0 = t0 - 64;
        const size_t tokb = (size_t)b * SEQ + (size_t)r * L;
        LDS_BARRIER();
        if (k == 3) Rn = (int)*qslot;
        if (!reuse) {
#pragma unroll
            for (int i = 0; i < 4; ++i) { const int c = tid + 512 * i, slot = (tk0 + (c >> 4)) & 255, ch = c & 15;
                *(LAS u32x4*)(lds + AT_K + slot * AT_STR + ch * 16) = pk[i]; *(LAS u32x4*)(lds + AT_V + slot * AT_VSTR + ch * 16) = pv[i]; } }
#pragma unroll
        for (int i = 4; i < 8; ++i) { const int c = tid + 512 * i, slot = (tk0 + (c >> 4)) & 255, ch = c & 15;
            *(LAS u32x4*)(lds + AT_K + slot * AT_STR + ch * 16) = pk[i]; *(LAS u32x4*)(lds + AT_V + slot * AT_VSTR + ch * 16) = pv[i]; }
        const int tq = t0 + 16 * wid + fr; const size_t qoff = (tokb + (size_t)tq) * 512 + h * 128;
        bf16x8 qf[4];
#pragma unroll
        for (int ks = 0; ks < 4; ++ks) qf[ks] = *(const bf16x8*)(QO + qoff + 32 * ks + 8 * fq);
        if (k < 3) { int g2, d2, L2, r2, jj2, h2, b2; geom(ug + 1, g2, d2, L2, r2, jj2, h2, b2); prefetch(ug + 1, jj2 > 0); }
        else if (Rn < NRUN) prefetch(4 * Rn, false);
        LDS_BARRIER();
        unsigned pulled = (unsigned)NRUN; if (k == 0 && tid == 0) pulled = (unsigned)F.G + __hip_atomic_fetch_add(qctr, 1u, __ATOMIC_RELAXED, __HIP_MEMORY_SCOPE_AGENT);
        f32x4 s[10]; float m = -1e30f;
        const LAS unsigned char* kbase = lds + AT_K + fr * AT_STR + (8 * fq) * 2;
        const int ktile0 = tk0 + 16 * wid;
        bf16x8 kfa[8], kfb[8];
#define LOADK(dst, kt0) do { _Pragma("unroll") for (int q_ = 0; q_ < 8; ++q_) { const int kt_ = (kt0) + (q_ >> 2); if (kt_ < 9) dst[q_] = *(const LAS bf16x8*)(kbase + ((ktile0 + 16 * kt_) & 255) * AT_STR + (q_ & 3) * 64); } } while (0)
#define MMAK(src, kt0) do { _Pragma("unroll") for (int q_ = 0; q_ < 8; ++q_) { const int kt_ = (kt0) + (q_ >> 2); if (kt_ < 9) s[kt_] = __builtin_amdgcn_mfma_f32_16x16x32_bf16(src[q_], qf[q_ & 3], s[kt_], 0, 0, 0); } } while (0)
#pragma unroll
        for (int kt = 0; kt < 10; ++kt) s[kt] = (f32x4){0.f, 0.f, 0.f, 0.f};
        LOADK(kfa, 0); __builtin_amdgcn_sched_barrier(0);
        LOADK(kfb, 2); __builtin_amdgcn_sched_barrier(0); MMAK(kfa, 0); __builtin_amdgcn_sched_barrier(0);
        LOADK(kfa, 4); __builtin_amdgcn_sched_barrier(0); MMAK(kfb, 2); __builtin_amdgcn_sched_barrier(0);
        LOADK(kfb, 6); __builtin_amdgcn_sched_barrier(0); MMAK(kfa, 4); __builtin_amdgcn_sched_barrier(0);
        LOADK(kfa, 8); __builtin_amdgcn_sched_barrier(0); MMAK(kfb, 6); __builtin_amdgcn_sched_barrier(0);
        MMAK(kfa, 8);
#undef LOADK
#undef MMAK
#pragma unroll
        for (int kt = 0; kt < 9; ++kt)
#pragma unroll
            for (int rg = 0; rg < 4; ++rg) { const int diff = 16 * kt + 4 * fq + rg - 64 - fr, tk = tk0 + 16 * wid + 16 * kt + 4 * fq + rg;
                const bool valid = (diff >= -64) && (diff <= 64) && (tk >= 0) && (tk < L);
                if (!valid) s[kt][rg] = -1e30f; m = fmaxf(m, s[kt][rg]); }
        m = fmaxf(m, __shfl_xor(m, 16)); m = fmaxf(m, __shfl_xor(m, 32));
        float l = 0.f;
#pragma unroll
        for (int kt = 0; kt < 9; ++kt)
#pragma unroll
            for (int rg = 0; rg < 4; ++rg) { const float p = __builtin_amdgcn_exp2f(1.4426950408889634f * (s[kt][rg] - m)); s[kt][rg] = p; l += p; }
        l += __shfl_xor(l, 16); l += __shfl_xor(l, 32);
        bf16x8 pf[5];
#pragma unroll
        for (int sidx = 0; sidx < 5; ++sidx) pf[sidx] = pack8(s[2 * sidx], s[2 * sidx + 1]);
        const float invl = __builtin_amdgcn_rcpf(l);
        int vr[10];
#pragma unroll
        for (int sidx = 0; sidx < 5; ++sidx) { const int r1 = tk0 + 16 * wid + 32 * sidx + 4 * fq + (fr >> 2), r2 = r1 + 16; vr[2 * sidx] = (r1 & 255) * AT_VSTR; vr[2 * sidx + 1] = (r2 & 255) * AT_VSTR; }
        const LAS unsigned char* vbase = lds + AT_V + (4 * (fr & 3)) * 2;
        bf16x8 vfa[5], vfb[5];
#define LOADV(dst, t) do { _Pragma("unroll") for (int q_ = 0; q_ < 5; ++q_) dst[q_] = cat8(trread(vbase + vr[2 * q_] + (t) * 32), trread(vbase + vr[2 * q_ + 1] + (t) * 32)); } while (0)
#define MMAV(src, t) do { f32x4 o_ = {0.f, 0.f, 0.f, 0.f}; _Pragma("unroll") for (int q_ = 0; q_ < 5; ++q_) o_ = __builtin_amdgcn_mfma_f32_16x16x32_bf16(src[q_], pf[q_], o_, 0, 0, 0); \
            u32x2 w_; w_.x = pk2(o_[0] * invl, o_[1] * invl); w_.y = pk2(o_[2] * invl, o_[3] * invl); *(u32x2*)(QO + qoff + 16 * (t) + 4 * fq) = w_; } while (0)
        LOADV(vfa, 0); __builtin_amdgcn_sched_barrier(0);
        LOADV(vfb, 1); __builtin_amdgcn_sched_barrier(0); MMAV(vfa, 0); __builtin_amdgcn_sched_barrier(0);
        LOADV(vfa, 2); __builtin_amdgcn_sched_barrier(0); MMAV(vfb, 1); __builtin_amdgcn_sched_barrier(0);
        LOADV(vfb, 3); __builtin_amdgcn_sched_barrier(0); MMAV(vfa, 2); __builtin_amdgcn_sched_barrier(0);
        LOADV(vfa, 4); __builtin_amdgcn_sched_barrier(0); MMAV(vfb, 3); __builtin_amdgcn_sched_barrier(0);
        LOADV(vfb, 5); __builtin_amdgcn_sched_barrier(0); MMAV(vfa, 4); __builtin_amdgcn_sched_barrier(0);
        LOADV(vfa, 6); __builtin_amdgcn_sched_barrier(0); MMAV(vfb, 5); __builtin_amdgcn_sched_barrier(0);
        LOADV(vfb, 7); __builtin_amdgcn_sched_barrier(0); MMAV(vfa, 6); __builtin_amdgcn_sched_barrier(0);
        MMAV(vfb, 7);
#undef LOADV
#undef MMAV
        if (fq == 0) LSEg[(tokb + (size_t)tq) * 4 + h] = m + 0.6931471805599453f * __builtin_amdgcn_logf(l);
        if (k == 0 && tid == 0) *qslot = pulled;
      }
      R = Rn;
    }
}

__device__ __forceinline__ void run_proj(const Frame& F, unsigned char* ws, const bf16_t* WIN, const bf16_t* Hh, const float* ropec, const float* ropes, int tau0, int ntiles) {
    pg8::Gemm gm{Hh, WIN + (size_t)tau0 * 256 * 1024, T, ntiles * 256, 1024}; pg8::StaticOrder S; S.init(T, ntiles * 256, F.G, F.bid);
    EpiProj E{tau0, ws, ropec, ropes};
    pg8::gemm_phase<EpiProj, pg8::StaticOrder, true, true>(F.lds, gm, S, E, F.wave);
}

#define XB_TMO      128
#define XB_XCNT(j)  (256  + 64 * (j))
#define XB_XSUB(j)  (1280 + 64 * (j))
#define XB_XGEN(j)  (2304 + 64 * (j))
#define XB_TOP      3328
#define XB_TOPGEN   3392
#define XCD_BAR_WORDS 3456
#define XB_SPIN_CAP (1u << 18)

__device__ __forceinline__ unsigned xb_ld(unsigned* p)              { return __hip_atomic_load(p, __ATOMIC_RELAXED, __HIP_MEMORY_SCOPE_AGENT); }
__device__ __forceinline__ unsigned xb_add(unsigned* p, unsigned v) { return __hip_atomic_fetch_add(p, v, __ATOMIC_RELAXED, __HIP_MEMORY_SCOPE_AGENT); }
__device__ __forceinline__ unsigned xb_xcc_id() { return (unsigned)__builtin_amdgcn_s_getreg((3 << 11) | 20) & 0xFu; }
#define XB_SPIN(cond, bar) do { unsigned _sp = 0; while (cond) { __builtin_amdgcn_s_sleep(1); \
    if ((++_sp & 255u) == 0u) { if (xb_ld(&(bar)[XB_TMO])) break; if (_sp > XB_SPIN_CAP) { atomicAdd(&(bar)[XB_TMO], 1u); break; } } } } while (0)

struct XcdBarrier {
    unsigned* bar; unsigned x;
    volatile LAS unsigned* st;
};

__device__ __forceinline__ XcdBarrier xcd_barrier_post(unsigned* bar, volatile LAS unsigned* st) {
    XcdBarrier b; b.bar = bar; b.x = xb_xcc_id(); b.st = st;
    if (threadIdx.x == 0) (void)xb_add(&bar[XB_XCNT(b.x)], 1u);
    return b;
}
__device__ __forceinline__ void xcd_barrier_complete(unsigned* bar, unsigned x, unsigned& nloc, unsigned& nx) {
    const unsigned G = gridDim.x * gridDim.y * gridDim.z;
    unsigned sum, cnt, mine, sp = 0u;
    for (;;) {
        sum = 0u; cnt = 0u; mine = 0u;
#pragma unroll
        for (unsigned j = 0; j < 16; ++j) { const unsigned c = xb_ld(&bar[XB_XCNT(j)]); sum += c; cnt += (c > 0u) ? 1u : 0u; mine = (j == x) ? c : mine; }
        if (sum == G) break;
        __builtin_amdgcn_s_sleep(1);
        if ((++sp & 255u) == 0u) { if (xb_ld(&bar[XB_TMO])) break; if (sp > XB_SPIN_CAP) { atomicAdd(&bar[XB_TMO], 1u); break; } }
    }
    nloc = mine > 0u ? mine : 1u; nx = cnt > 0u ? cnt : 1u;
}

__device__ __forceinline__ void xcd_barrier(const XcdBarrier& b, const bool leader_thread) {
    asm volatile("s_waitcnt vmcnt(0)" ::: "memory");
    __syncthreads();
    if (leader_thread) {
        unsigned* bar = b.bar;
        __builtin_amdgcn_s_waitcnt(0);
        unsigned nloc = b.st[0], nx = b.st[1];
        if (nloc == 0u) { xcd_barrier_complete(bar, b.x, nloc, nx); b.st[0] = nloc; b.st[1] = nx; }
        const unsigned old = xb_add(&bar[XB_XSUB(b.x)], 1u);
        const unsigned gen = old / nloc;
        if (old + 1u == (gen + 1u) * nloc) {
            __builtin_amdgcn_fence(__ATOMIC_RELEASE, "agent");
            asm volatile("s_waitcnt vmcnt(0)" ::: "memory");
            const unsigned og = xb_add(&bar[XB_TOP], 1u);
            const unsigned tg = og / nx;
            if (og + 1u == (tg + 1u) * nx) xb_add(&bar[XB_TOPGEN], 1u);
            else XB_SPIN(xb_ld(&bar[XB_TOPGEN]) == tg, bar);
            __builtin_amdgcn_fence(__ATOMIC_ACQUIRE, "agent");
            xb_add(&bar[XB_XGEN(b.x)], 1u);
            asm volatile("s_waitcnt vmcnt(0)" ::: "memory");
        } else {
            XB_SPIN(xb_ld(&bar[XB_XGEN(b.x)]) == gen, bar);
            __builtin_amdgcn_fence(__ATOMIC_ACQUIRE, "agent");
            asm volatile("s_waitcnt vmcnt(0)" ::: "memory");
        }
    }
    __syncthreads();
}

constexpr int COMB_X = 2;
constexpr int CW_BAR = 4096;
constexpr size_t CTL_ZERO_BYTES = 64 * 1024;
constexpr int MISC_OFF = LDS_BYTES - 256;

#define LAUNDER() do { asm volatile("" : "+s"(F.wave), "+s"(F.bid), "+s"(F.G)); F.lane = fresh_lane(); F.tid = F.wave * 64 + F.lane; asm volatile("" : "+s"(ws)); } while (0)
#define GRID_BAR() do { XcdBarrier bb_ = bar; asm volatile("" : "+s"(bb_.bar), "+s"(bb_.x)); xcd_barrier(bb_, (F.wave * 64 + fresh_lane()) == 0); LAUNDER(); } while (0)

__global__ void __launch_bounds__(NTHR, 2) hybrid_fwd(Args args) {
    extern __shared__ __attribute__((aligned(16))) unsigned char lds_raw[];
    Frame F; F.lds = (LAS unsigned char*)lds_raw; F.tid = threadIdx.x; F.lane = F.tid & 63; F.wave = __builtin_amdgcn_readfirstlane(F.tid >> 6); F.G = gridDim.x; F.bid = blockIdx.x;
    unsigned char* ws = args.ws;
    volatile LAS unsigned* MISC = (volatile LAS unsigned*)(F.lds + MISC_OFF);
    if (F.tid < 64) MISC[F.tid] = 0u;
    __syncthreads();
    XcdBarrier bar = xcd_barrier_post((unsigned*)(ws + WS_CTL) + CW_BAR, MISC + 8);

    phase_prologue(F, args);
    __syncthreads(); LAUNDER();
#pragma unroll 1
    for (int layer = 0; layer < 2; ++layer) {
        LAUNDER();
        const float* ropec = (const float*)(ws + WS_ROPEC); const float* ropes = (const float*)(ws + WS_ROPES);
        const bf16_t* WIN = (const bf16_t*)(ws + WS_WIN + layer * WIN_BYTES);
        const bf16_t* Hh = (const bf16_t*)(ws + WS_H);
        if (layer == 0) phase_prep(F, args, 0, args.in[0], nullptr, nullptr, args.in[1]); else phase_prep(F, args, 1, args.in[0], args.out, args.in[11], args.in[1] + 1024);
        GRID_BAR();
        run_proj(F, ws, WIN, Hh, ropec, ropes, 0, 20);
        GRID_BAR();
        phase_attn(F, args, (unsigned*)(ws + WS_CTL) + 8192 + 64 * layer);
        GRID_BAR();
        {
            const int half = F.G >> 1; const bool five = F.bid < half;
            const int nch = five ? COMB_X : 8 - COMB_X, ch0 = five ? F.bid * COMB_X : half * COMB_X + (F.bid - half) * (8 - COMB_X);
            if (F.G == 256) phase_comb_a(F, args, ch0, nch); else phase_comb_a(F, args, (T / 32) * F.bid / F.G, (T / 32) * (F.bid + 1) / F.G - (T / 32) * F.bid / F.G); }
        LAUNDER();
        run_proj(F, ws, WIN, Hh, ropec, ropes, 20, 9);
        GRID_BAR();
        phase_gla_pre(F, args, layer);
        GRID_BAR();
        phase_gla_scan(F, args);
        GRID_BAR();
        run_proj(F, ws, WIN, Hh, ropec, ropes, 29, 12);
        GRID_BAR();
        phase_comb_b(F, args, layer);
        GRID_BAR();
        { pg8::Gemm gm{(const bf16_t*)(ws + X_OF), (const bf16_t*)(ws + WS_WA + layer * 3 * MiB), T, 1024, 1536}; pg8::StaticOrder S; S.init(T, 1024, F.G, F.bid);
          EpiMerge E{(const bf16_t*)(ws + X_GA), (const bf16_t*)(ws + X_GB), (bf16_t*)(ws + WS_H)};
          pg8::gemm_phase<EpiMerge, pg8::StaticOrder, true, true>(F.lds, gm, S, E, F.wave); }
        GRID_BAR();
        { pg8::Gemm gm{(const bf16_t*)(ws + WS_H), (const bf16_t*)(ws + WS_WO + layer * 2 * MiB), T, 1024, 1024}; pg8::StaticOrder S; S.init(T, 1024, F.G, F.bid);
          EpiOut E{(bf16_t*)(ws + X_OUT), (float*)(ws + WS_ROWSS)};
          pg8::gemm_phase<EpiOut, pg8::StaticOrder, true, true>(F.lds, gm, S, E, F.wave); }
        GRID_BAR();
    }
    phase_prep(F, args, 2, args.out, args.out, args.in[11] + 1024, nullptr);
}

extern "C" void kernel_launch(void* const* d_in, const int* in_sizes, int n_in, void* d_out, int out_size, void* d_ws, size_t ws_size, hipStream_t stream) {
    static int grid = 0;
    if (grid == 0) {
        if (n_in != 12 || out_size != T * DM || ws_size < WS_END) { fprintf(stderr, "kernel_launch: unexpected shapes (n_in %d out %d ws %zu)\n", n_in, out_size, ws_size); grid = -1; return; }
        int dev = 0, cus = 0;
        if (hipGetDevice(&dev) != hipSuccess || hipDeviceGetAttribute(&cus, hipDeviceAttributeMultiprocessorCount, dev) != hipSuccess) { grid = -1; return; }
        if (hipFuncSetAttribute((const void*)hybrid_fwd, hipFuncAttributeMaxDynamicSharedMemorySize, LDS_BYTES) != hipSuccess) { grid = -1; return; }
        grid = cus;
    }
    if (grid < 0) return;
    if (hipMemsetAsync((char*)d_ws + WS_CTL, 0, CTL_ZERO_BYTES, stream) != hipSuccess) return;
    Args a{};
    for (int i = 0; i < 12; ++i) a.in[i] = (const float*)d_in[i];
    a.out = (float*)d_out; a.ws = (unsigned char*)d_ws; a.ph_lo = 0; a.ph_hi = 0;
    hipLaunchKernelGGL(hybrid_fwd, dim3(grid), dim3(NTHR), LDS_BYTES, stream, a);
}
```

Baseline: 2.549 ms.

## Prefetch operands across phases, simplify masking, flatten barrier, and store residual as bf16

Bundles many unrelated changes. Query fragments in both the GLA scan and the windowed attention are prefetched from global memory one step ahead instead of being staged in LDS. The gate-prep loads are double-buffered in registers, the row loops in prep and combine are unrolled wider, and the attention masking now applies the band check only to edge tiles and folds the max subtraction into an FMA. The grid barrier spins directly on the top-level counter instead of a separate generation word. The RoPE table computation is dropped from the prologue, and the mode-1/mode-2 residual is round-tripped as bf16 in the upper half of the float buffer, which lowers precision. COMB_X changes from 2 to 0.

```diff
diff --git a/kernel.hip b/kernel.hip
--- a/kernel.hip
+++ b/kernel.hip
@@ -286,7 +286,7 @@
 #pragma unroll
             for (int m = 0; m < 4; ++m)
 #pragma unroll
-                for (int bj = 0; bj < 2; ++bj) g[m][bj] = *(const u32x4*)((const unsigned char*)GA + (unsigned)((((u.pm * 8 + (2 * u.pn + bj)) * 8 + (ai * 4 + m)) * 512 + tix) * 16));
+                for (int bj = 0; bj < 2; ++bj) g[m][bj] = __builtin_nontemporal_load((const u32x4*)((const unsigned char*)GA + (unsigned)((((u.pm * 8 + (2 * u.pn + bj)) * 8 + (ai * 4 + m)) * 512 + tix) * 16)));
 #pragma unroll
             for (int m = 0; m < 4; ++m)
 #pragma unroll
@@ -303,7 +303,7 @@
 #pragma unroll
             for (int m = 0; m < 4; ++m)
 #pragma unroll
-                for (int bj = 0; bj < 2; ++bj) g[m][bj] = *(const u32x4*)((const unsigned char*)GB + (unsigned)((((u.pm * 8 + (2 * u.pn + bj)) * 8 + (ai * 4 + m)) * 512 + tix) * 16));
+                for (int bj = 0; bj < 2; ++bj) g[m][bj] = __builtin_nontemporal_load((const u32x4*)((const unsigned char*)GB + (unsigned)((((u.pm * 8 + (2 * u.pn + bj)) * 8 + (ai * 4 + m)) * 512 + tix) * 16)));
 #pragma unroll
             for (int m = 0; m < 4; ++m) { const size_t off = (size_t)(row0 + ai * 128 + m * 16) * 1024 + col0;
 #pragma unroll
@@ -354,8 +354,12 @@
     if (ldd == 0) ldd = K;
     const int nblk = Ndst / 32, kb = item / nblk, nb = item % nblk, k0 = 64 * kb, n0 = 32 * nb;
     const int np = n0 + (lane & 31); float sc = 1.f; int src = np; if (IS_WIN) src = win_src(np, sc);
-#pragma unroll 8
-    for (int i = 0; i < 32; ++i) { const int kk = 2 * i + (lane >> 5); float v = 0.f; if (src >= 0) v = W[(size_t)(k0 + kk) * Nsrc + src] * sc; scr[kk * 33 + (lane & 31)] = v; }
+    float v[32];
+    const float* wp = W + (size_t)(k0 + (lane >> 5)) * Nsrc + (src >= 0 ? src : 0);
+#pragma unroll
+    for (int i = 0; i < 32; ++i) v[i] = wp[(size_t)(2 * i) * Nsrc];
+#pragma unroll
+    for (int i = 0; i < 32; ++i) scr[(2 * i + (lane >> 5)) * 33 + (lane & 31)] = src >= 0 ? v[i] * sc : 0.f;
     asm volatile("s_waitcnt lgkmcnt(0)" ::: "memory");
     const int c = lane & 7;
 #pragma unroll
@@ -375,10 +379,6 @@
         if (r < I_WB) { transpose_item<false>(a.in[9] + (size_t)l * 1024 * 1024, 1024, 1024, 1024, (bf16_t*)(a.ws + WS_WA + l * 3 * MiB), scr, r, F.lane, 1536, 512); continue; } r -= I_WB;
         transpose_item<false>(a.in[10] + (size_t)l * 1024 * 1024, 1024, 1024, 1024, (bf16_t*)(a.ws + WS_WO + l * 2 * MiB), scr, r, F.lane);
     }
-    float* rc = (float*)(a.ws + WS_ROPEC); float* rs = (float*)(a.ws + WS_ROPES);
-    for (int e = F.bid * NTHR + F.tid; e < SEQ * 16; e += F.G * NTHR) { const int pos = e >> 4, i = e & 15;
-        const float inv = (float)pow(500000.0, -(double)(2 * i) / 32.0); const float ang = (float)pos * inv;
-        rc[e] = (float)cos((double)ang); rs[e] = (float)sin((double)ang); }
 }
 
 __device__ __forceinline__ void phase_prep(const Frame& F, const Args& a, int mode, const float* xprev, float* xout, const float* wpost, const float* wpre) {
@@ -387,17 +387,24 @@
     f32x4 wpo[4], wpr[4];
 #pragma unroll
     for (int j = 0; j < 4; ++j) { wpo[j] = (mode != 0) ? *((const f32x4*)wpost + F.lane + 64 * j) : (f32x4){0.f, 0.f, 0.f, 0.f}; wpr[j] = (mode != 2) ? *((const f32x4*)wpre + F.lane + 64 * j) : (f32x4){0.f, 0.f, 0.f, 0.f}; }
-    for (int row0 = gw; row0 < T; row0 += 2 * NGW) {
-        f32x4 v[2][4]; u32x2 ov[2][4]; float ssv[2];
-#pragma unroll
-        for (int rr = 0; rr < 2; ++rr) { const int row = row0 + rr * NGW; const f32x4* xr = (const f32x4*)(xprev + (size_t)row * DM) + F.lane;
-#pragma unroll
-            for (int j = 0; j < 4; ++j) v[rr][j] = __builtin_nontemporal_load(xr + 64 * j);
+    constexpr int NR = 4;
+    for (int row0 = gw; row0 < T; row0 += NR * NGW) {
+        f32x4 v[NR][4]; u32x2 ov[NR][4]; float ssv[NR];
+#pragma unroll
+        for (int rr = 0; rr < NR; ++rr) { const int row = row0 + rr * NGW; const f32x4* xr = (const f32x4*)(xprev + (size_t)row * DM) + F.lane;
+            if (mode == 2) {
+                const u32x2* xb = (const u32x2*)((const unsigned char*)xprev + (size_t)row * (DM * 4) + DM * 2) + F.lane;
+#pragma unroll
+                for (int j = 0; j < 4; ++j) { const u32x2 t = __builtin_nontemporal_load(xb + 64 * j); v[rr][j] = (f32x4){bflo(t.x), bfhi(t.x), bflo(t.y), bfhi(t.y)}; }
+            } else {
+#pragma unroll
+                for (int j = 0; j < 4; ++j) v[rr][j] = __builtin_nontemporal_load(xr + 64 * j);
+            }
             if (mode != 0) { ssv[rr] = rowss[(size_t)row * 16 + (F.lane & 15)]; const u32x2* orow = (const u32x2*)(OUT + (size_t)row * DM) + F.lane;
 #pragma unroll
                 for (int j = 0; j < 4; ++j) ov[rr][j] = __builtin_nontemporal_load(orow + 64 * j); } }
 #pragma unroll
-        for (int rr = 0; rr < 2; ++rr) { const int row = row0 + rr * NGW;
+        for (int rr = 0; rr < NR; ++rr) { const int row = row0 + rr * NGW;
             if (mode != 0) {
                 float ss = ssv[rr];
                 ss += __shfl_xor(ss, 1); ss += __shfl_xor(ss, 2); ss += __shfl_xor(ss, 4); ss += __shfl_xor(ss, 8);
@@ -405,9 +412,15 @@
 #pragma unroll
                 for (int j = 0; j < 4; ++j) { const u32x2 o = ov[rr][j]; const f32x4 w = wpo[j];
                     v[rr][j][0] += bflo(o.x) * rstd * w[0]; v[rr][j][1] += bfhi(o.x) * rstd * w[1]; v[rr][j][2] += bflo(o.y) * rstd * w[2]; v[rr][j][3] += bfhi(o.y) * rstd * w[3]; }
-                f32x4* xo = (f32x4*)(xout + (size_t)row * DM) + F.lane;
-#pragma unroll
-                for (int j = 0; j < 4; ++j) __builtin_nontemporal_store(v[rr][j], xo + 64 * j);
+                if (mode == 1) {
+                    u32x2* xb = (u32x2*)((unsigned char*)xout + (size_t)row * (DM * 4) + DM * 2) + F.lane;
+#pragma unroll
+                    for (int j = 0; j < 4; ++j) { u32x2 t; t.x = pk2(v[rr][j][0], v[rr][j][1]); t.y = pk2(v[rr][j][2], v[rr][j][3]); __builtin_nontemporal_store(t, xb + 64 * j); }
+                } else {
+                    f32x4* xo = (f32x4*)(xout + (size_t)row * DM) + F.lane;
+#pragma unroll
+                    for (int j = 0; j < 4; ++j) __builtin_nontemporal_store(v[rr][j], xo + 64 * j);
+                }
             }
             if (mode != 2) {
                 float s = 0.f;
@@ -437,15 +450,20 @@
 #pragma unroll
     for (int i = 0; i < 16; ++i) w[i] = *(const f32x2*)(Wup + i * 512 + c2);
     const f32x2 bz = *(const f32x2*)(bias + c2);
+    u32x4 nq[8], nk[8]; f32x4 nl;
+#define GP_FETCH(it) do { const size_t t0_ = (size_t)(it) * 64; _Pragma("unroll") for (int i = 0; i < 8; ++i) { const int c = tid + 512 * i, r = c >> 6, ch = c & 63; \
+            nq[i] = __builtin_nontemporal_load((const u32x4*)(GQ + (t0_ + r) * 512 + ch * 8)); nk[i] = __builtin_nontemporal_load((const u32x4*)(GK + (t0_ + r) * 512 + ch * 8)); } \
+        nl = *(const f32x4*)(LR + t0_ * 32 + 4 * tid); } while (0)
+    if (F.bid < NB * 64) GP_FETCH(F.bid);
     for (int item = F.bid; item < NB * 64; item += F.G) {
         const size_t tok0 = (size_t)item * 64;
         __syncthreads();
 #pragma unroll
         for (int i = 0; i < 8; ++i) { const int c = tid + 512 * i, r = c >> 6, ch = c & 63;
-            *(LAS u32x4*)(lds + GP_Q + r * 1024 + ch * 16) = __builtin_nontemporal_load((const u32x4*)(GQ + (tok0 + r) * 512 + ch * 8));
-            *(LAS u32x4*)(lds + GP_K + r * 1024 + ch * 16) = __builtin_nontemporal_load((const u32x4*)(GK + (tok0 + r) * 512 + ch * 8)); }
-        *(LAS f32x4*)(lds + GP_LR + 16 * tid) = *(const f32x4*)(LR + tok0 * 32 + 4 * tid);
-        __syncthreads();
+            *(LAS u32x4*)(lds + GP_Q + r * 1024 + ch * 16) = nq[i]; *(LAS u32x4*)(lds + GP_K + r * 1024 + ch * 16) = nk[i]; }
+        *(LAS f32x4*)(lds + GP_LR + 16 * tid) = nl;
+        if (item + F.G < NB * 64) GP_FETCH(item + F.G);
+        LDS_BARRIER();
         f32x2 accum = {0.f, 0.f};
 #pragma unroll 4
         for (int s0 = 0; s0 < 64; ++s0) { const int t = dir ? 63 - s0 : s0;
@@ -478,13 +496,11 @@
 __device__ __forceinline__ bf16x8 pack8(const f32x4& a, const f32x4& b) { u32x4 w; w.x = pk2(a[0], a[1]); w.y = pk2(a[2], a[3]); w.z = pk2(b[0], b[1]); w.w = pk2(b[2], b[3]); return __builtin_bit_cast(bf16x8, w); }
 
 #define GS_LANE_VARS() const int lane = lane0, fr = lane & 15, fq = lane >> 4; (void)fr; (void)fq
-#define GS_LOAD_CHUNK(ch) do { const int ch_ = (ch); const unsigned char* q_ = qdb + (size_t)ch_ * 65536 + lqk; const unsigned char* k_ = kib + (size_t)ch_ * 65536 + lqk; const unsigned char* v_ = gvb + (size_t)ch_ * 65536 + lv; \
-        pq[0] = *(const u32x4*)(q_); pq[1] = *(const u32x4*)(q_ + 128); pq[2] = *(const u32x4*)(q_ + 8192); pq[3] = *(const u32x4*)(q_ + 8192 + 128); \
+#define GS_LOAD_CHUNK(ch) do { const int ch_ = (ch); const unsigned char* k_ = kib + (size_t)ch_ * 65536 + lqk; const unsigned char* v_ = gvb + (size_t)ch_ * 65536 + lv; \
         pk[0] = *(const u32x4*)(k_); pk[1] = *(const u32x4*)(k_ + 128); pk[2] = *(const u32x4*)(k_ + 8192); pk[3] = *(const u32x4*)(k_ + 8192 + 128); \
         pv[0] = __builtin_nontemporal_load((const u32x4*)(v_)); pv[1] = __builtin_nontemporal_load((const u32x4*)(v_ + 8192)); \
         if (lane < 32) pdec = *(const float*)(decb + (size_t)ch_ * 2048 + (32 * sw + lane) * 4); } while (0)
-#define GS_STAGE(bufi) do { LAS unsigned char* nl_ = F.lds + (bufi) * GS_BUF; LAS unsigned char* p_ = nl_ + GS_QD + ra * GS_STR + ci; LAS unsigned char* k2_ = nl_ + GS_KI + ra * GS_KSTR + ci; LAS unsigned char* v2_ = nl_ + GS_V + ra * GS_VSTR + ci; \
-        *(LAS u32x4*)(p_) = pq[0]; *(LAS u32x4*)(p_ + 128) = pq[1]; *(LAS u32x4*)(p_ + 8 * GS_STR) = pq[2]; *(LAS u32x4*)(p_ + 8 * GS_STR + 128) = pq[3]; \
+#define GS_STAGE(bufi) do { LAS unsigned char* nl_ = F.lds + (bufi) * GS_BUF; LAS unsigned char* k2_ = nl_ + GS_KI + ra * GS_KSTR + ci; LAS unsigned char* v2_ = nl_ + GS_V + ra * GS_VSTR + ci; \
         *(LAS u32x4*)(k2_) = pk[0]; *(LAS u32x4*)(k2_ + 128) = pk[1]; *(LAS u32x4*)(k2_ + 8 * GS_KSTR) = pk[2]; *(LAS u32x4*)(k2_ + 8 * GS_KSTR + 128) = pk[3]; \
         *(LAS u32x4*)(v2_) = pv[0]; *(LAS u32x4*)(v2_ + 8 * GS_VSTR) = pv[1]; if (lane < 32) *(LAS float*)(nl_ + GS_DEC + (32 * sw + lane) * 4) = pdec; } while (0)
 #define GS_STAGE_VARS() const int ra = 16 * sw + (lane >> 3), ci = (lane & 7) * 16; const unsigned lqk = (unsigned)(ra * 1024 + ci), lv = lqk
@@ -502,7 +518,7 @@
         {   GS_LANE_VARS(); const int tid = wid * 64 + lane;
             LAS unsigned char* p = F.lds + GS_ST + (tid >> 3) * GS_STR + (tid & 7) * 16; *(LAS u32x4*)p = (u32x4){0u, 0u, 0u, 0u}; *(LAS u32x4*)(p + 128) = (u32x4){0u, 0u, 0u, 0u}; }
         if (wid < 4) {
-            const int cb = wid;
+            const int wix = ((wid & 1) << 1) | (wid >> 1); const int cb = dir ? wix : 3 - wix;
             const int sA = dir ? 1 : 0, sB = 1 - sA;
             const bool both = dir ? (cb <= 1) : (cb >= 2);
             float mk[2][4];
@@ -512,15 +528,17 @@
 #pragma unroll
                     for (int r = 0; r < 4; ++r) { const int j = 32 * sD + 16 * jj + 4 * fq + r; mk[jj][r] = (dir ? (j > c) : (j <= c)) ? 1.f : 0.f; } }
             u32x2 ow[4] = {{0u, 0u}, {0u, 0u}, {0u, 0u}, {0u, 0u}}; unsigned char* oc = ob;
+            bf16x8 qb[4];
+            {   GS_LANE_VARS(); const unsigned char* qp = qdb + (size_t)(dir ? 63 : 0) * 65536 + (unsigned)((16 * cb + fr) * 1024 + 16 * fq);
+#pragma unroll
+                for (int ks = 0; ks < 4; ++ks) qb[ks] = *(const bf16x8*)(qp + 64 * ks); }
             __syncthreads();
             for (int step = 0; step < 64; ++step) {
                 GS_LANE_VARS();
                 const int chunk = dir ? 63 - step : step;
                 const LAS unsigned char* lds = F.lds + (step & 1) * GS_BUF;
                 const LAS unsigned char* stR = F.lds + GS_ST + (step & 1) * GS_STB;
-                bf16x8 qb[4], stf[4][4], kaA[2][4], kaB[2][4], viA[4], viB[4];
-#pragma unroll
-                for (int ks = 0; ks < 4; ++ks) qb[ks] = *(const LAS bf16x8*)(lds + GS_QD + (16 * cb + fr) * GS_STR + (32 * ks + 8 * fq) * 2);
+                bf16x8 stf[4][4], kaA[2][4], kaB[2][4], viA[4], viB[4];
 #pragma unroll
                 for (int jj = 0; jj < 2; ++jj)
 #pragma unroll
@@ -559,10 +577,12 @@
                 f32x4 oT[4];
 #pragma unroll
                 for (int t = 0; t < 4; ++t) oT[t] = (f32x4){0.f, 0.f, 0.f, 0.f};
-#pragma unroll
-                for (int ks = 0; ks < 4; ++ks)
-#pragma unroll
-                    for (int t = 0; t < 4; ++t) oT[t] = __builtin_amdgcn_mfma_f32_16x16x32_bf16(stf[t][ks], qb[ks], oT[t], 0, 0, 0);
+                {   const unsigned char* qpn = qdb + (size_t)(dir ? 62 - step : step + 1) * 65536 + (unsigned)((16 * cb + fr) * 1024 + 16 * fq);
+#pragma unroll
+                    for (int ks = 0; ks < 4; ++ks) {
+#pragma unroll
+                        for (int t = 0; t < 4; ++t) oT[t] = __builtin_amdgcn_mfma_f32_16x16x32_bf16(stf[t][ks], qb[ks], oT[t], 0, 0, 0);
+                        if (step < 63) qb[ks] = *(const bf16x8*)(qpn + 64 * ks); } }
                 if (both) {
 #pragma unroll
                     for (int jj = 0; jj < 2; ++jj)
@@ -592,7 +612,7 @@
                 for (int t = 0; t < 4; ++t) *(u32x2*)(oc + lo + 32 * t) = ow[t]; }
         } else {
             const int sw = wid - 4;
-            u32x4 pq[4], pk[4], pv[2]; float pdec = 0.f;
+            u32x4 pk[4], pv[2]; float pdec = 0.f;
             {   GS_LANE_VARS(); GS_STAGE_VARS(); GS_LOAD_CHUNK(dir ? 63 : 0); GS_STAGE(0); GS_LOAD_CHUNK(dir ? 62 : 1); }
             f32x4 S[2][4];
 #pragma unroll
@@ -663,19 +683,18 @@
     const float* LSE = (const float*)(a.ws + WS_LSE); const bf16_t* ZA = (const bf16_t*)(a.ws + X_ZA); bf16_t* YA = (bf16_t*)(a.ws + X_OF);
     const int head = F.lane >> 4;
     for (int ch = ch0; ch < ch0 + nch; ++ch) {
-#pragma unroll 1
-        for (int trip = 0; trip < 2; ++trip) {
-            const int tokb = ch * 32 + F.wave + 16 * trip;
-            float l0[2], l1[2], l2[2]; u32x4 a0[2], a1[2], a2[2], z[2];
-#pragma unroll
-            for (int rr = 0; rr < 2; ++rr) { const int tok = tokb + 8 * rr; const size_t off = (size_t)tok * 512 + 8 * F.lane;
+        {
+            const int tokb = ch * 32 + F.wave;
+            float l0[4], l1[4], l2[4]; u32x4 a0[4], a1[4], a2[4], z[4];
+#pragma unroll
+            for (int rr = 0; rr < 4; ++rr) { const int tok = tokb + 8 * rr; const size_t off = (size_t)tok * 512 + 8 * F.lane;
                 const int sq = tok & (SEQ - 1), bb = tok & ~(SEQ - 1); const int t1 = bb | ((sq & 3) << 10) | (sq >> 2), t2 = bb | ((sq & 15) << 8) | (sq >> 4);
                 const size_t off1 = (size_t)t1 * 512 + 8 * F.lane, off2 = (size_t)t2 * 512 + 8 * F.lane;
                 l0[rr] = LSE[(size_t)tok * 4 + head]; l1[rr] = LSE[(size_t)T * 4 + (size_t)t1 * 4 + head]; l2[rr] = LSE[(size_t)2 * T * 4 + (size_t)t2 * 4 + head];
                 a0[rr] = __builtin_nontemporal_load((const u32x4*)((const bf16_t*)(a.ws + X_QO) + off)); a1[rr] = __builtin_nontemporal_load((const u32x4*)((const bf16_t*)(a.ws + X_QO + 32 * MiB) + off1)); a2[rr] = __builtin_nontemporal_load((const u32x4*)((const bf16_t*)(a.ws + X_QO + 64 * MiB) + off2));
                 z[rr] = __builtin_nontemporal_load((const u32x4*)(ZA + off)); }
 #pragma unroll
-            for (int rr = 0; rr < 2; ++rr) { const int tok = tokb + 8 * rr;
+            for (int rr = 0; rr < 4; ++rr) { const int tok = tokb + 8 * rr;
                 const float mx = fmaxf(l0[rr], fmaxf(l1[rr], l2[rr]));
                 float w0 = __builtin_amdgcn_exp2f(1.4426950408889634f * (l0[rr] - mx)), w1 = __builtin_amdgcn_exp2f(1.4426950408889634f * (l1[rr] - mx)), w2 = __builtin_amdgcn_exp2f(1.4426950408889634f * (l2[rr] - mx));
                 const float inv = __builtin_amdgcn_rcpf(w0 + w1 + w2); w0 *= inv; w1 *= inv; w2 *= inv;
@@ -685,7 +704,7 @@
                 y.y = pk2((w0 * bflo(p.y) + w1 * bflo(q.y) + w2 * bflo(r.y)) * siluf_(bflo(zz.y)), (w0 * bfhi(p.y) + w1 * bfhi(q.y) + w2 * bfhi(r.y)) * siluf_(bfhi(zz.y)));
                 y.z = pk2((w0 * bflo(p.z) + w1 * bflo(q.z) + w2 * bflo(r.z)) * siluf_(bflo(zz.z)), (w0 * bfhi(p.z) + w1 * bfhi(q.z) + w2 * bfhi(r.z)) * siluf_(bfhi(zz.z)));
                 y.w = pk2((w0 * bflo(p.w) + w1 * bflo(q.w) + w2 * bflo(r.w)) * siluf_(bflo(zz.w)), (w0 * bfhi(p.w) + w1 * bfhi(q.w) + w2 * bfhi(r.w)) * siluf_(bfhi(zz.w)));
-                *(u32x4*)(YA + (size_t)tok * OF_LD + 8 * F.lane) = y; }
+                __builtin_nontemporal_store(y, (u32x4*)(YA + (size_t)tok * OF_LD + 8 * F.lane));   }
         }
     }
 }
@@ -710,9 +729,15 @@
         for (int i = 4; i < 8; ++i) { const int c = tid + 512 * i, row = c >> 4, ch = c & 15, tk = tk0 + row; const int tkc = tk < 0 ? 0 : (tk >= L ? L - 1 : tk);
             const size_t go = (tokb + (size_t)tkc) * 512 + h * 128 + ch * 8; pk[i] = *(const u32x4*)(KA + go); pv[i] = *(const u32x4*)(VA + go); }
     };
+    bf16x8 qf[4];
+    const unsigned qvoff = (unsigned)(fr * 1024 + fq * 16);
+    auto loadq = [&](int ug) { int g, d, L, r, jj, h, b; geom(ug, g, d, L, r, jj, h, b);
+        const unsigned char* Qg = a.ws + X_QO + (size_t)g * 32 * MiB + ((size_t)b * SEQ + (size_t)r * L + (size_t)(128 * jj + 16 * wid)) * 1024 + (size_t)h * 256;
+#pragma unroll
+        for (int ks = 0; ks < 4; ++ks) qf[ks] = *(const bf16x8*)(Qg + qvoff + 64 * ks); };
     volatile LAS unsigned* qslot = (volatile LAS unsigned*)(F.lds + LDS_BYTES - 256 + 64);
     int R = F.bid;
-    if (R < NRUN) prefetch(4 * R, false);
+    if (R < NRUN) { prefetch(4 * R, false); loadq(4 * R); }
     while (R < NRUN) {
       int Rn = NRUN;
 #pragma unroll 1
@@ -724,7 +749,7 @@
         const int t0 = 128 * jj, tk0 = t0 - 64;
         const size_t tokb = (size_t)b * SEQ + (size_t)r * L;
         LDS_BARRIER();
-        if (k == 3) Rn = (int)*qslot;
+        if (k == 3) Rn = __builtin_amdgcn_readfirstlane((int)*qslot);
         if (!reuse) {
 #pragma unroll
             for (int i = 0; i < 4; ++i) { const int c = tid + 512 * i, slot = (tk0 + (c >> 4)) & 255, ch = c & 15;
@@ -733,13 +758,10 @@
         for (int i = 4; i < 8; ++i) { const int c = tid + 512 * i, slot = (tk0 + (c >> 4)) & 255, ch = c & 15;
             *(LAS u32x4*)(lds + AT_K + slot * AT_STR + ch * 16) = pk[i]; *(LAS u32x4*)(lds + AT_V + slot * AT_VSTR + ch * 16) = pv[i]; }
         const int tq = t0 + 16 * wid + fr; const size_t qoff = (tokb + (size_t)tq) * 512 + h * 128;
-        bf16x8 qf[4];
-#pragma unroll
-        for (int ks = 0; ks < 4; ++ks) qf[ks] = *(const bf16x8*)(QO + qoff + 32 * ks + 8 * fq);
         if (k < 3) { int g2, d2, L2, r2, jj2, h2, b2; geom(ug + 1, g2, d2, L2, r2, jj2, h2, b2); prefetch(ug + 1, jj2 > 0); }
         else if (Rn < NRUN) prefetch(4 * Rn, false);
         LDS_BARRIER();
-        unsigned pulled = (unsigned)NRUN; if (k == 0 && tid == 0) pulled = (unsigned)F.G + __hip_atomic_fetch_add(qctr, 1u, __ATOMIC_RELAXED, __HIP_MEMORY_SCOPE_AGENT);
+        unsigned pulled = 0u; if (k == 0 && tid == 0) pulled = __hip_atomic_fetch_add(qctr, 1u, __ATOMIC_RELAXED, __HIP_MEMORY_SCOPE_AGENT);
         f32x4 s[10]; float m = -1e30f;
         const LAS unsigned char* kbase = lds + AT_K + fr * AT_STR + (8 * fq) * 2;
         const int ktile0 = tk0 + 16 * wid;
@@ -754,20 +776,28 @@
         LOADK(kfb, 6); __builtin_amdgcn_sched_barrier(0); MMAK(kfa, 4); __builtin_amdgcn_sched_barrier(0);
         LOADK(kfa, 8); __builtin_amdgcn_sched_barrier(0); MMAK(kfb, 6); __builtin_amdgcn_sched_barrier(0);
         MMAK(kfa, 8);
+        if (k < 3) loadq(ug + 1); else if (Rn < NRUN) loadq(4 * Rn);
 #undef LOADK
 #undef MMAK
+        {   const int kb = tk0 + 16 * wid;
+#pragma unroll
+            for (int rg = 0; rg < 4; ++rg) { const int j = 4 * fq + rg; if (j < fr) s[0][rg] = -1e30f; if (j > fr) s[8][rg] = -1e30f; }
+            if (kb < 0 || kb + 144 > L) {
+                asm volatile("" ::: "memory");
+#pragma unroll
+                for (int kt = 0; kt < 9; ++kt)
+#pragma unroll
+                    for (int rg = 0; rg < 4; ++rg) { const int tk = kb + 16 * kt + 4 * fq + rg; if (tk < 0 || tk >= L) s[kt][rg] = -1e30f; } }
+#pragma unroll
+            for (int kt = 0; kt < 9; ++kt)
+#pragma unroll
+                for (int rg = 0; rg < 4; ++rg) m = fmaxf(m, s[kt][rg]); }
+        m = fmaxf(m, __shfl_xor(m, 16)); m = fmaxf(m, __shfl_xor(m, 32));
+        float l = 0.f; const float mc = -1.4426950408889634f * m;
 #pragma unroll
         for (int kt = 0; kt < 9; ++kt)
 #pragma unroll
-            for (int rg = 0; rg < 4; ++rg) { const int diff = 16 * kt + 4 * fq + rg - 64 - fr, tk = tk0 + 16 * wid + 16 * kt + 4 * fq + rg;
-                const bool valid = (diff >= -64) && (diff <= 64) && (tk >= 0) && (tk < L);
-                if (!valid) s[kt][rg] = -1e30f; m = fmaxf(m, s[kt][rg]); }
-        m = fmaxf(m, __shfl_xor(m, 16)); m = fmaxf(m, __shfl_xor(m, 32));
-        float l = 0.f;
-#pragma unroll
-        for (int kt = 0; kt < 9; ++kt)
-#pragma unroll
-            for (int rg = 0; rg < 4; ++rg) { const float p = __builtin_amdgcn_exp2f(1.4426950408889634f * (s[kt][rg] - m)); s[kt][rg] = p; l += p; }
+            for (int rg = 0; rg < 4; ++rg) { const float p = __builtin_amdgcn_exp2f(__builtin_fmaf(s[kt][rg], 1.4426950408889634f, mc)); s[kt][rg] = p; l += p; }
         l += __shfl_xor(l, 16); l += __shfl_xor(l, 32);
         bf16x8 pf[5];
 #pragma unroll
@@ -793,7 +823,7 @@
 #undef LOADV
 #undef MMAV
         if (fq == 0) LSEg[(tokb + (size_t)tq) * 4 + h] = m + 0.6931471805599453f * __builtin_amdgcn_logf(l);
-        if (k == 0 && tid == 0) *qslot = pulled;
+        if (k == 0 && tid == 0) *qslot = pulled + (unsigned)F.G;
       }
       R = Rn;
     }
@@ -859,13 +889,12 @@
             asm volatile("s_waitcnt vmcnt(0)" ::: "memory");
             const unsigned og = xb_add(&bar[XB_TOP], 1u);
             const unsigned tg = og / nx;
-            if (og + 1u == (tg + 1u) * nx) xb_add(&bar[XB_TOPGEN], 1u);
-            else XB_SPIN(xb_ld(&bar[XB_TOPGEN]) == tg, bar);
+            if (og + 1u != (tg + 1u) * nx) XB_SPIN(xb_ld(&bar[XB_TOP]) < (tg + 1u) * nx, bar);
             __builtin_amdgcn_fence(__ATOMIC_ACQUIRE, "agent");
             xb_add(&bar[XB_XGEN(b.x)], 1u);
             asm volatile("s_waitcnt vmcnt(0)" ::: "memory");
         } else {
-            XB_SPIN(xb_ld(&bar[XB_XGEN(b.x)]) == gen, bar);
+            XB_SPIN(xb_ld(&bar[XB_TOP]) < (gen + 1u) * nx, bar);
             __builtin_amdgcn_fence(__ATOMIC_ACQUIRE, "agent");
             asm volatile("s_waitcnt vmcnt(0)" ::: "memory");
         }
@@ -873,7 +902,7 @@
     __syncthreads();
 }
 
-constexpr int COMB_X = 2;
+constexpr int COMB_X = 0;
 constexpr int CW_BAR = 4096;
 constexpr size_t CTL_ZERO_BYTES = 64 * 1024;
 constexpr int MISC_OFF = LDS_BYTES - 256;
```

After: 2.413 ms. -5.3%, faster.
